# Kernel optimization log

Measured on AMD Instinct MI355X. Metric: run time of the kernel, lower is better.

Reference implementation:

```python
"""One inference step of a 2-layer hybrid decoder trunk (YOCO-style dual path).

Layer pattern (DEPTH layers, N_A = DEPTH // 2 pooling layers, then N_B = DEPTH - N_A MLA layers):
  A layer : h += pool_scale * GroupLinear(causal multi-scale mean pool(u) - u),  u = RMSNorm(h)
  B layer : h += MLA(RMSNorm(h)) attending to ONE shared compressed latent + rotary key,
            computed once from the stream after the last A layer (incl. its MLP and PLE add)
  every layer then: h += W2 relu(W1 RMSNorm(h))^2 ;  h += sigmoid(RMSNorm(h) Wg) * (p[i] Wp)
  final RMSNorm.

Inputs:
  x_prompt (BATCH, SEQ, D_MODEL), x_sample (DEC_BATCH, DEC_SEQ, D_MODEL)
  p_prompt (DEPTH, BATCH, SEQ, PLE_DIM), p_sample (DEPTH, DEC_BATCH, DEC_SEQ, PLE_DIM)
  state_pool (N_A, DEC_BATCH, POOL_BUF, D_MODEL): last POOL_BUF normalised pooling inputs
  cache_latent (N_POOL_PAGES, PAGE_SIZE, KV_RANK), cache_krope (N_POOL_PAGES, PAGE_SIZE, QK_ROPE): paged
  page_table (DEC_BATCH, PAST_LEN // PAGE_SIZE) int32, then the weights.

Returns the tuple
  (y_prompt (BATCH, SEQ, D_MODEL),
   y_sample (DEC_BATCH, DEC_SEQ, D_MODEL),
   pool_prompt (N_A, BATCH, POOL_BUF, D_MODEL),
   pool_sample (N_A, DEC_BATCH, POOL_BUF, D_MODEL),
   latent_prompt (BATCH, SEQ, KV_RANK), krope_prompt (BATCH, SEQ, QK_ROPE),
   latent_sample (DEC_BATCH, DEC_SEQ, KV_RANK), krope_sample (DEC_BATCH, DEC_SEQ, QK_ROPE))
"""
import math
import jax, jax.numpy as jnp
from jax import lax

D_MODEL = 1024
BATCH = 2
SEQ = 8192
DEPTH = 2
DEC_BATCH = 128
DEC_SEQ = 8
PAST_LEN = 8192
PAGE_SIZE = 128

N_A = DEPTH // 2
N_B = DEPTH - N_A
POOL_WINDOWS = (2, 4, 8, 16)
POOL_GROUPS = 4
POOL_GC = D_MODEL // POOL_GROUPS
POOL_BUF = max(POOL_WINDOWS) - 1
N_HEADS = D_MODEL // 128
Q_RANK = 3 * D_MODEL // 8
KV_RANK = D_MODEL // 4
QK_NOPE = 128
QK_ROPE = 64
V_DIM = 128
SM_SCALE = 1.0 / math.sqrt(QK_NOPE + QK_ROPE)
ROPE_THETA = 10000.0
D_FF = 4 * D_MODEL
PLE_DIM = 256
Q_BLOCK = 128
NORM_EPS = 1e-6
NEG_INF = -1e30


def _rmsnorm(x, g):
    xf = x.astype(jnp.float32)
    y = xf * lax.rsqrt(jnp.mean(xf * xf, axis=-1, keepdims=True) + NORM_EPS)
    return (y * g.astype(jnp.float32)).astype(x.dtype)


def _rope(x, pos):
    half = x.shape[-1] // 2
    inv_freq = jnp.power(ROPE_THETA, -jnp.arange(half, dtype=jnp.float32) / half)
    ang = pos.astype(jnp.float32)[:, None] * inv_freq[None, :]
    cos = jnp.cos(ang)[:, None, :]
    sin = jnp.sin(ang)[:, None, :]
    xf = x.astype(jnp.float32)
    x1, x2 = xf[..., :half], xf[..., half:]
    return jnp.concatenate([x1 * cos - x2 * sin, x2 * cos + x1 * sin], axis=-1).astype(x.dtype)


def _pool_mixer(u, buf, start_pos, w_grp, scale):
    T = u.shape[1]
    u_ext = jnp.concatenate([buf.astype(u.dtype), u], axis=1)
    cs = jnp.cumsum(u_ext.astype(jnp.float32), axis=1)
    cs = jnp.concatenate([jnp.zeros_like(cs[:, :1]), cs], axis=1)
    end = cs[:, POOL_BUF + 1:POOL_BUF + 1 + T]
    pos = start_pos + jnp.arange(T)
    uf = u.astype(jnp.float32)
    diffs = []
    for g, w in enumerate(POOL_WINDOWS):
        sl = slice(g * POOL_GC, (g + 1) * POOL_GC)
        win = end[..., sl] - cs[:, POOL_BUF + 1 - w:POOL_BUF + 1 - w + T, sl]
        cnt = jnp.minimum(pos + 1, w).astype(jnp.float32)[None, :, None]
        diffs.append(win / cnt - uf[..., sl])
    d = jnp.stack(diffs, axis=2).astype(u.dtype)
    mixed = jnp.einsum('btgc,gcd->btgd', d, w_grp).reshape(u.shape)
    return mixed * scale, u_ext[:, -POOL_BUF:]


def _shared_kv(h, pos, norm_kv, w_dkv, kv_norm):
    ckr = _rmsnorm(h, norm_kv) @ w_dkv
    c = _rmsnorm(ckr[..., :KV_RANK], kv_norm)
    kr = _rope(ckr[..., KV_RANK:][:, :, None, :], pos)[:, :, 0, :]
    return c, kr


def _mla_queries(u, pos, w_dq, q_norm, w_uq, w_uk):
    cq = _rmsnorm(u @ w_dq, q_norm)
    q = jnp.einsum('btr,rhe->bthe', cq, w_uq)
    q_lat = jnp.einsum('bthn,rhn->bthr', q[..., :QK_NOPE], w_uk)
    return q_lat, _rope(q[..., QK_NOPE:], pos)


def _latent_attend(q_lat, q_rope, parts):
    scores = []
    for c, kr, mask in parts:
        s = (jnp.einsum('bqhr,bkr->bhqk', q_lat, c)
             + jnp.einsum('bqhe,bke->bhqk', q_rope, kr)).astype(jnp.float32) * SM_SCALE
        if mask is not None:
            s = jnp.where(mask, s, NEG_INF)
        scores.append(s)
    probs = jax.nn.softmax(jnp.concatenate(scores, axis=-1), axis=-1)
    outs = []
    off = 0
    for c, _, _ in parts:
        n = c.shape[1]
        outs.append(jnp.einsum('bhqk,bkr->bqhr', probs[..., off:off + n].astype(c.dtype), c))
        off += n
    return sum(outs[1:], outs[0])


def _prompt_attention(q_lat, q_rope, c, kr):
    b, S = q_lat.shape[:2]
    nb = S // Q_BLOCK
    k_pos = jnp.arange(S)

    def blk(args):
        ql, qr, qpos = args
        mask = k_pos[None, :] <= qpos[:, None]
        return _latent_attend(ql, qr, [(c, kr, mask)])

    def split(a):
        return jnp.moveaxis(a.reshape((b, nb, Q_BLOCK) + a.shape[2:]), 1, 0)

    out = lax.map(blk, (split(q_lat), split(q_rope), k_pos.reshape(nb, Q_BLOCK)))
    return jnp.moveaxis(out, 0, 1).reshape((b, S) + out.shape[3:])


def _trunk(x, p, pool_state, past_c, past_kr, start_pos, w):
    T = x.shape[1]
    pos = start_pos + jnp.arange(T)
    h = x
    new_pool = []
    c = kr = None
    for i in range(DEPTH):
        u = _rmsnorm(h, w['norm_mix'][i])
        if i < N_A:
            mix, buf = _pool_mixer(u, pool_state[i], start_pos, w['pool_w'][i], w['pool_scale'][i])
            new_pool.append(buf)
        else:
            j = i - N_A
            q_lat, q_rope = _mla_queries(u, pos, w['w_dq'][j], w['q_norm'][j], w['w_uq'][j], w['w_uk'])
            if past_c is None:
                att = _prompt_attention(q_lat, q_rope, c, kr)
            else:
                causal = jnp.arange(T)[None, :] <= jnp.arange(T)[:, None]
                att = _latent_attend(q_lat, q_rope, [(past_c, past_kr, None), (c, kr, causal)])
            o = jnp.einsum('bqhr,rhv->bqhv', att, w['w_uv'])
            mix = jnp.einsum('bqhv,hvd->bqd', o, w['w_o'][j])
        h = h + mix
        a = jax.nn.relu(_rmsnorm(h, w['norm_mlp'][i]) @ w['w_up'][i])
        h = h + (a * a) @ w['w_down'][i]
        gate = jax.nn.sigmoid(_rmsnorm(h, w['norm_ple'][i]) @ w['w_ple_gate'][i])
        h = h + gate * (p[i] @ w['w_ple_proj'][i])
        if i == N_A - 1:
            c, kr = _shared_kv(h, pos, w['norm_kv'], w['w_dkv'], w['kv_norm'])
    return _rmsnorm(h, w['norm_final']), jnp.stack(new_pool), c, kr


def setup_inputs(seed: int = 0) -> dict:
    key = jax.random.key(seed)
    ks = iter(jax.random.split(key, 40))
    f32 = jnp.float32

    def nrm(shape, scale=1.0):
        return jax.random.normal(next(ks), shape, f32) * scale

    def gain(shape):
        return 1.0 + 0.1 * nrm(shape)

    n_pages = PAST_LEN // PAGE_SIZE
    n_pool = (DEC_BATCH * n_pages * 5) // 4
    page_table = jax.random.permutation(next(ks), n_pool)[:DEC_BATCH * n_pages]
    page_table = page_table.reshape(DEC_BATCH, n_pages).astype(jnp.int32)
    return {
        'x_prompt': nrm((BATCH, SEQ, D_MODEL)),
        'x_sample': nrm((DEC_BATCH, DEC_SEQ, D_MODEL)),
        'p_prompt': nrm((DEPTH, BATCH, SEQ, PLE_DIM)),
        'p_sample': nrm((DEPTH, DEC_BATCH, DEC_SEQ, PLE_DIM)),
        'state_pool': nrm((N_A, DEC_BATCH, POOL_BUF, D_MODEL)),
        'cache_latent': nrm((n_pool, PAGE_SIZE, KV_RANK)),
        'cache_krope': nrm((n_pool, PAGE_SIZE, QK_ROPE)),
        'page_table': page_table,
        'norm_mix': gain((DEPTH, D_MODEL)),
        'norm_mlp': gain((DEPTH, D_MODEL)),
        'norm_ple': gain((DEPTH, D_MODEL)),
        'pool_w': nrm((N_A, POOL_GROUPS, POOL_GC, POOL_GC), POOL_GC ** -0.5),
        'pool_scale': gain((N_A, D_MODEL)),
        'norm_kv': gain((D_MODEL,)),
        'w_dkv': nrm((D_MODEL, KV_RANK + QK_ROPE), D_MODEL ** -0.5),
        'kv_norm': gain((KV_RANK,)),
        'w_uk': nrm((KV_RANK, N_HEADS, QK_NOPE), KV_RANK ** -0.5),
        'w_uv': nrm((KV_RANK, N_HEADS, V_DIM), KV_RANK ** -0.5),
        'w_dq': nrm((N_B, D_MODEL, Q_RANK), D_MODEL ** -0.5),
        'q_norm': gain((N_B, Q_RANK)),
        'w_uq': nrm((N_B, Q_RANK, N_HEADS, QK_NOPE + QK_ROPE), Q_RANK ** -0.5),
        'w_o': nrm((N_B, N_HEADS, V_DIM, D_MODEL), (N_HEADS * V_DIM) ** -0.5),
        'w_up': nrm((DEPTH, D_MODEL, D_FF), D_MODEL ** -0.5),
        'w_down': nrm((DEPTH, D_FF, D_MODEL), D_FF ** -0.5),
        'w_ple_gate': nrm((DEPTH, D_MODEL, D_MODEL), D_MODEL ** -0.5),
        'w_ple_proj': nrm((DEPTH, PLE_DIM, D_MODEL), PLE_DIM ** -0.5),
        'norm_final': gain((D_MODEL,)),
    }


def reference(x_prompt, x_sample, p_prompt, p_sample, state_pool, cache_latent, cache_krope, page_table,
              norm_mix, norm_mlp, norm_ple, pool_w, pool_scale, norm_kv, w_dkv, kv_norm, w_uk, w_uv,
              w_dq, q_norm, w_uq, w_o, w_up, w_down, w_ple_gate, w_ple_proj, norm_final):
    w = dict(norm_mix=norm_mix, norm_mlp=norm_mlp, norm_ple=norm_ple, pool_w=pool_w,
             pool_scale=pool_scale, norm_kv=norm_kv, w_dkv=w_dkv, kv_norm=kv_norm, w_uk=w_uk,
             w_uv=w_uv, w_dq=w_dq, q_norm=q_norm, w_uq=w_uq, w_o=w_o, w_up=w_up, w_down=w_down,
             w_ple_gate=w_ple_gate, w_ple_proj=w_ple_proj, norm_final=norm_final)
    zero_pool = jnp.zeros((N_A, x_prompt.shape[0], POOL_BUF, D_MODEL), x_prompt.dtype)
    y_prompt, pool_prompt, latent_prompt, krope_prompt = _trunk(
        x_prompt, p_prompt, zero_pool, None, None, 0, w)
    b = page_table.shape[0]
    n_past = page_table.shape[1] * PAGE_SIZE
    past_c = cache_latent[page_table].reshape(b, n_past, KV_RANK)
    past_kr = cache_krope[page_table].reshape(b, n_past, QK_ROPE)
    y_sample, pool_sample, latent_sample, krope_sample = _trunk(
        x_sample, p_sample, state_pool, past_c, past_kr, PAST_LEN, w)
    return (y_prompt, y_sample, pool_prompt, pool_sample, latent_prompt, krope_prompt, latent_sample, krope_sample)
```

## Files before the change

kernel.hip:

```cpp
#include <hip/hip_runtime.h>
#include <cstdio>
#include <cstdint>

#ifndef MK_N_LAUNCHES
#define MK_N_LAUNCHES 1
#endif

#define GAS __attribute__((address_space(1)))
#define LAS __attribute__((address_space(3)))
typedef unsigned short bf16_t;
typedef short bf16x8 __attribute__((ext_vector_type(8)));
typedef float f32x4 __attribute__((ext_vector_type(4)));
typedef float f32x16 __attribute__((ext_vector_type(16)));
typedef unsigned u32x2 __attribute__((ext_vector_type(2)));
typedef unsigned u32x4 __attribute__((ext_vector_type(4)));

constexpr int D = 1024, FF = 4096, PLE = 256, SEQ = 8192, NBATCH = 2, DB = 128, DS = 8;
constexpr int MP = NBATCH * SEQ;
constexpr int MS = DB * DS;
constexpr int M = MP + MS;
constexpr int KVR = 256, ROPE = 64, QR = 384, NH = 8, NOPE = 128, VD = 128, QH = NOPE + ROPE;
constexpr int NDKVQ = 768;
constexpr int PAST = 8192, PAGE = 128, NPG = PAST / PAGE;
constexpr float EPS = 1e-6f;
constexpr float SM_SCALE = 0.07216878364870322f;
constexpr float LOG2E = 1.4426950408889634f;
constexpr float CEXP = SM_SCALE * LOG2E;
constexpr int NPOS = PAST + DS;

constexpr size_t O_Y = 0;
constexpr size_t O_PP = (size_t)M * D;
constexpr size_t O_PS = O_PP + (size_t)NBATCH * 15 * D;
constexpr size_t O_LP = O_PS + (size_t)DB * 15 * D;
constexpr size_t O_KP = O_LP + (size_t)MP * KVR;
constexpr size_t O_LS = O_KP + (size_t)MP * ROPE;
constexpr size_t O_KS = O_LS + (size_t)MS * KVR;
constexpr size_t O_END = O_KS + (size_t)MS * ROPE;

constexpr size_t al256(size_t x) { return (x + 255) / 256 * 256; }
constexpr size_t WS_CTL = 0, CTL_BYTES = 1u << 20;
constexpr size_t WS_WPOOL = CTL_BYTES;
constexpr size_t WS_WUP   = WS_WPOOL + al256((size_t)1024 * 256 * 2);
constexpr size_t WS_WDOWN = WS_WUP   + al256((size_t)2 * FF * D * 2);
constexpr size_t WS_WGATE = WS_WDOWN + al256((size_t)2 * FF * D * 2);
constexpr size_t WS_WPROJ = WS_WGATE + al256((size_t)2 * D * D * 2);
constexpr size_t WS_WDKVQ = WS_WPROJ + al256((size_t)2 * D * PLE * 2);
constexpr size_t WS_WUQ   = WS_WDKVQ + al256((size_t)NDKVQ * D * 2);
constexpr size_t WS_WUKT  = WS_WUQ   + al256((size_t)NH * QH * QR * 2);
constexpr size_t WS_WUVT  = WS_WUKT  + al256((size_t)1024 * 256 * 2);
constexpr size_t WS_WUKB  = WS_WUVT  + al256((size_t)1024 * 256 * 2);
constexpr size_t WS_WO    = WS_WUKB  + al256((size_t)1024 * 256 * 2);
constexpr size_t WS_CS    = WS_WO    + al256((size_t)D * D * 2);
constexpr size_t WS_RSTD0 = WS_CS    + al256((size_t)NPOS * 64 * 4);
constexpr size_t WS_DBUF  = WS_RSTD0 + al256((size_t)M * 4);
constexpr size_t WS_PB    = WS_DBUF  + al256((size_t)M * D * 2);
constexpr size_t WS_HBA   = WS_PB    + al256((size_t)2 * M * PLE * 2);
constexpr size_t WS_HBB   = WS_HBA   + al256((size_t)M * D * 2);
constexpr size_t WS_SSQ   = WS_HBB   + al256((size_t)M * D * 2);
constexpr size_t WS_ABUF  = WS_SSQ   + al256((size_t)6 * M * 16 * 4);
constexpr size_t WS_PROJ  = WS_ABUF  + al256((size_t)M * FF * 2);
constexpr size_t WS_RAW   = WS_PROJ  + al256((size_t)2 * M * D * 2);
constexpr size_t WS_CB    = WS_RAW   + al256((size_t)M * NDKVQ * 4);
constexpr size_t WS_KRBS  = WS_CB    + al256((size_t)M * KVR * 2);
constexpr size_t WS_CQB   = WS_KRBS  + al256((size_t)MS * ROPE * 2);
constexpr size_t WS_RSTDQ = WS_CQB   + al256((size_t)M * QR * 2);
constexpr size_t WS_QBUF  = WS_RSTDQ + al256((size_t)M * 4);
constexpr size_t WS_QS    = WS_QBUF  + al256((size_t)M * NH * QH * 2);
constexpr size_t WS_KFULL = WS_QS    + al256((size_t)MS * NH * 320 * 2);
constexpr size_t WS_VT    = WS_KFULL + al256((size_t)16 * SEQ * QH * 2);
constexpr size_t WS_OBUF  = WS_VT    + al256((size_t)16 * VD * SEQ * 2);
constexpr size_t WS_PART  = WS_OBUF  + al256((size_t)M * D * 2);
constexpr size_t WS_ML    = WS_PART  + al256((size_t)DB * 8 * 64 * 256 * 4);
constexpr size_t WS_END   = WS_ML    + al256((size_t)DB * 8 * 64 * 2 * 4);

constexpr int CW_BAR = 4096;

constexpr int RING_BYTES = 131072;
constexpr int LDS_BYTES = 147456;
constexpr int MISC_OFF = LDS_BYTES - 256;

typedef float f32x2 __attribute__((ext_vector_type(2)));
typedef __bf16 nbf16x2 __attribute__((ext_vector_type(2)));
__device__ __forceinline__ unsigned pk2(float lo, float hi) { const f32x2 v = {lo, hi}; return __builtin_bit_cast(unsigned, __builtin_convertvector(v, nbf16x2)); }
__device__ __forceinline__ unsigned f2bf(float f) { return pk2(f, 0.f) & 0xffffu; }
__device__ __forceinline__ float bf2f(unsigned short b) { return __builtin_bit_cast(float, ((unsigned)b) << 16); }
__device__ __forceinline__ f32x4 unpk4(u32x2 w) { f32x4 r; r.x = __builtin_bit_cast(float, w.x << 16); r.y = __builtin_bit_cast(float, w.x & 0xffff0000u); r.z = __builtin_bit_cast(float, w.y << 16); r.w = __builtin_bit_cast(float, w.y & 0xffff0000u); return r; }
__device__ __forceinline__ bf16x8 pack8(const float* v) { u32x4 w; w.x = pk2(v[0], v[1]); w.y = pk2(v[2], v[3]); w.z = pk2(v[4], v[5]); w.w = pk2(v[6], v[7]); return __builtin_bit_cast(bf16x8, w); }
__device__ __forceinline__ bf16x8 pack8v(f32x4 a, f32x4 b) { u32x4 w; w.x = pk2(a.x, a.y); w.y = pk2(a.z, a.w); w.z = pk2(b.x, b.y); w.w = pk2(b.z, b.w); return __builtin_bit_cast(bf16x8, w); }
__device__ __forceinline__ float wave_sum(float v) {
#pragma unroll
    for (int o = 1; o < 64; o <<= 1) v += __shfl_xor(v, o);
    return v;
}
__device__ __forceinline__ int crow(int r, int hi) { return (r & 3) + 8 * (r >> 2) + 4 * hi; }
#define LDS_WAIT() asm volatile("s_waitcnt lgkmcnt(0)" ::: "memory")
#define VM_WAIT() asm volatile("s_waitcnt vmcnt(0)" ::: "memory")

#define XB_TMO      128
#define XB_XCNT(j)  (256  + 64 * (j))
#define XB_XSUB(j)  (1280 + 64 * (j))
#define XB_XGEN(j)  (2304 + 64 * (j))
#define XB_TOP      3328
#define XB_TOPGEN   3392
#define XCD_BAR_WORDS 3456
#define XB_SPIN_CAP (1u << 18)
__device__ __forceinline__ unsigned xb_ld(unsigned* p)              { return __hip_atomic_load(p, __ATOMIC_RELAXED, __HIP_MEMORY_SCOPE_AGENT); }
__device__ __forceinline__ unsigned xb_add(unsigned* p, unsigned v) { return __hip_atomic_fetch_add(p, v, __ATOMIC_RELAXED, __HIP_MEMORY_SCOPE_AGENT); }
__device__ __forceinline__ unsigned xb_xcc_id() { return (unsigned)__builtin_amdgcn_s_getreg((3 << 11) | 20) & 0xFu; }
#define XB_SPIN(cond, bar) do { unsigned _sp = 0; while (cond) { __builtin_amdgcn_s_sleep(1); \
    if ((++_sp & 255u) == 0u) { if (xb_ld(&(bar)[XB_TMO])) break; if (_sp > XB_SPIN_CAP) { atomicAdd(&(bar)[XB_TMO], 1u); break; } } } } while (0)
struct XcdBarrier { unsigned* bar; unsigned x; volatile LAS unsigned* st; };
__device__ __forceinline__ XcdBarrier xcd_barrier_post(unsigned* bar, volatile LAS unsigned* st) {
    XcdBarrier b; b.bar = bar; b.x = xb_xcc_id(); b.st = st;
    if (threadIdx.x == 0) (void)xb_add(&bar[XB_XCNT(b.x)], 1u);
    return b;
}
__device__ __forceinline__ void xcd_barrier_complete(unsigned* bar, unsigned x, unsigned& nloc, unsigned& nx) {
    const unsigned G = gridDim.x * gridDim.y * gridDim.z;
    unsigned sum, cnt, mine, sp = 0u;
    for (;;) {
        sum = 0u; cnt = 0u; mine = 0u;
#pragma unroll
        for (unsigned j = 0; j < 16; ++j) { const unsigned c = xb_ld(&bar[XB_XCNT(j)]); sum += c; cnt += (c > 0u) ? 1u : 0u; mine = (j == x) ? c : mine; }
        if (sum == G) break;
        __builtin_amdgcn_s_sleep(1);
        if ((++sp & 255u) == 0u) { if (xb_ld(&bar[XB_TMO])) break; if (sp > XB_SPIN_CAP) { atomicAdd(&bar[XB_TMO], 1u); break; } }
    }
    nloc = mine > 0u ? mine : 1u; nx = cnt > 0u ? cnt : 1u;
}
__device__ __forceinline__ void xcd_barrier(const XcdBarrier& b) {
    asm volatile("s_waitcnt vmcnt(0)" ::: "memory");
    __syncthreads();
    if (threadIdx.x == 0) {
        unsigned* bar = b.bar;
        __builtin_amdgcn_s_waitcnt(0);
        unsigned nloc = b.st[0], nx = b.st[1];
        if (nloc == 0u) { xcd_barrier_complete(bar, b.x, nloc, nx); b.st[0] = nloc; b.st[1] = nx; }
        const unsigned old = xb_add(&bar[XB_XSUB(b.x)], 1u);
        const unsigned gen = old / nloc;
        if (old + 1u == (gen + 1u) * nloc) {
            __builtin_amdgcn_fence(__ATOMIC_RELEASE, "agent");
            asm volatile("s_waitcnt vmcnt(0)" ::: "memory");
            const unsigned og = xb_add(&bar[XB_TOP], 1u);
            const unsigned tg = og / nx;
            if (og + 1u == (tg + 1u) * nx) xb_add(&bar[XB_TOPGEN], 1u);
            else XB_SPIN(xb_ld(&bar[XB_TOPGEN]) == tg, bar);
            __builtin_amdgcn_fence(__ATOMIC_ACQUIRE, "agent");
            xb_add(&bar[XB_XGEN(b.x)], 1u);
            asm volatile("s_waitcnt vmcnt(0)" ::: "memory");
        } else {
            XB_SPIN(xb_ld(&bar[XB_XGEN(b.x)]) == gen, bar);
            __builtin_amdgcn_fence(__ATOMIC_ACQUIRE, "agent");
            asm volatile("s_waitcnt vmcnt(0)" ::: "memory");
        }
    }
    __syncthreads();
}

namespace pg8 {
constexpr int BM = 256, BK = 64, HALF = 128, HTB = HALF * BK * 2, STAGE_BYTES = 8 * HTB, NXCD = 8, WGM = 8;
__host__ __device__ __forceinline__ int lds_byte(int r, int c) { const int st = (r >> 4) * 2 + (c >> 5), rr = r & 15, cc = c & 31, ob = rr * 64 + cc * 2; return st * 1024 + (ob ^ (((ob >> 9) & 1) << 5)); }
__host__ __device__ __forceinline__ int perm32(int rho) { const int n = rho >> 4, i = rho & 15; return 8 * (i >> 2) + 4 * n + (i & 3); }
__host__ __device__ __forceinline__ void stage_rc(int b, int& R, int& C) { const int st = b / 1024, sb = b % 1024, swz = sb ^ (((sb >> 9) & 1) << 5); R = (st >> 1) * 16 + swz / 64; C = (st & 1) * 32 + (swz % 64) / 2; }
struct Unit { int pm, pn; };
struct Gemm { const bf16_t* A; const bf16_t* Bt; int M, N, K, lda, apn; };
struct StaticOrder {
    int nM, nN, nwg, G, c;
    __device__ __forceinline__ void init(int M, int N, int G_, int c_) { nM = M / BM; nN = N / BM; nwg = nM * nN; G = G_; c = c_; }
    __device__ __forceinline__ bool next(int i, Unit& u) const {
        const long L = (long)i * G + c; if (L >= nwg) return false;
        int wgid = (int)L; { const int q = nwg / NXCD, r = nwg % NXCD, xcd = wgid % NXCD, off = wgid / NXCD; wgid = (xcd < r ? xcd * (q + 1) : r * (q + 1) + (xcd - r) * q) + off; }
        const int nig = WGM * nN, gid = wgid / nig, fm = gid * WGM, gsz = (nM - fm) < WGM ? (nM - fm) : WGM;
        u.pm = fm + ((wgid % nig) % gsz); u.pn = (wgid % nig) / gsz; return true;
    }
};
template <class Epi>
__device__ __forceinline__ void gemm_phase(LAS unsigned char* lds, const Gemm g, const StaticOrder& S, const Epi& E) {
    const int tid = threadIdx.x, wid = __builtin_amdgcn_readfirstlane(tid >> 6), lane = tid & 63, wr = wid >> 2, wc = wid & 3, fr = lane & 15, fq = lane >> 4;
    const int K = g.K, nt = K / BK, lda = g.lda;
    unsigned voffA[2], voffB[2];
#pragma unroll
    for (int i = 0; i < 2; ++i) { int R, C; stage_rc(tid * 16 + i * 8192, R, C);
        const int Rb = Epi::PERM ? ((R & ~31) + perm32(R & 31)) : R;
        voffA[i] = (unsigned)(R * lda + C) * 2u; voffB[i] = (unsigned)(Rb * K + C) * 2u; }
    const size_t kstep = (size_t)(BK * 2);
    const size_t hstepA = (size_t)HALF * lda * 2, hstepB = (size_t)HALF * K * 2;
    const size_t tstepA = 2 * hstepA, tstepB = 2 * hstepB, pnA = (size_t)g.apn * 2;
    const unsigned ldsw = (unsigned)wid * 1024u;
    const int aoff = lds_byte(wr * 64 + fr, fq * 8), boff = lds_byte(wc * 32 + fr, fq * 8);
#define PG8_SA(b, h) (((b) * 2 + (h)) * HTB)
#define PG8_SB(b, h) ((4 + (b) * 2 + (h)) * HTB)
#define PG8_STAGE(bufoff, gbase, voff) do { _Pragma("unroll") for (int _i = 0; _i < 2; ++_i) \
        __builtin_amdgcn_global_load_lds((const unsigned*)((const char*)(gbase) + (voff)[_i]), (LAS unsigned*)(lds + (bufoff) + ldsw + _i * 8192), 16, 0, 0); } while (0)
#define PG8_LDA(dst, b, h) do { _Pragma("unroll") for (int m = 0; m < 4; ++m) _Pragma("unroll") for (int k = 0; k < 2; ++k) dst[m][k] = *(const LAS bf16x8*)(lds + PG8_SA(b, h) + aoff + m * 2048 + k * 1024); } while (0)
#define PG8_LDB(dst, b, h) do { _Pragma("unroll") for (int n = 0; n < 2; ++n) _Pragma("unroll") for (int k = 0; k < 2; ++k) dst[n][k] = *(const LAS bf16x8*)(lds + PG8_SB(b, h) + boff + n * 2048 + k * 1024); } while (0)
#define PG8_MMA(ai, bj, At, Bt) do { __builtin_amdgcn_s_setprio(1); _Pragma("unroll") for (int m = 0; m < 4; ++m) _Pragma("unroll") for (int n = 0; n < 2; ++n) _Pragma("unroll") for (int k = 0; k < 2; ++k) \
        acc[ai][bj][m][n] = __builtin_amdgcn_mfma_f32_16x16x32_bf16(Bt[n][k], At[m][k], acc[ai][bj][m][n], 0, 0, 0); __builtin_amdgcn_s_setprio(0); } while (0)
#define PG8_WAIT_V(n) asm volatile("s_waitcnt vmcnt(" #n ")" ::: "memory")
#define PG8_WAIT_L(n) asm volatile("s_waitcnt lgkmcnt(" #n ")" ::: "memory")
#define PG8_BAR __builtin_amdgcn_s_barrier()
#define PG8_SCHED __builtin_amdgcn_sched_barrier(0)
    Unit cur, nxt; int ui = 0;
    if (!S.next(0, cur)) return;
    f32x4 acc[2][2][4][2];
#pragma unroll
    for (int a = 0; a < 2; ++a)
#pragma unroll
        for (int b = 0; b < 2; ++b)
#pragma unroll
            for (int m = 0; m < 4; ++m)
#pragma unroll
                for (int n = 0; n < 2; ++n) acc[a][b][m][n] = (f32x4){0.f, 0.f, 0.f, 0.f};
    bf16x8 At[4][2], B0[2][2], B1[2][2];
    const char* cA = (const char*)g.A + (size_t)cur.pm * tstepA + (size_t)cur.pn * pnA; const char* cB = (const char*)g.Bt + (size_t)cur.pn * tstepB;
    PG8_STAGE(PG8_SB(0, 0), cB, voffB); PG8_STAGE(PG8_SB(0, 1), cB + hstepB, voffB); PG8_STAGE(PG8_SA(0, 0), cA, voffA); PG8_STAGE(PG8_SA(0, 1), cA + hstepA, voffA);
    if (wr == 1) PG8_BAR;
    PG8_WAIT_V(2); PG8_BAR;
    PG8_STAGE(PG8_SB(1, 0), cB + kstep, voffB); PG8_STAGE(PG8_SA(1, 0), cA + kstep, voffA); PG8_STAGE(PG8_SB(1, 1), cB + hstepB + kstep, voffB);
    PG8_WAIT_V(6); PG8_BAR;
    for (;;) {
        const bool has_next = S.next(ui + 1, nxt);
        const char* nA = has_next ? (const char*)g.A + (size_t)nxt.pm * tstepA + (size_t)nxt.pn * pnA : cA; const char* nB = has_next ? (const char*)g.Bt + (size_t)nxt.pn * tstepB : cB;
#pragma unroll 1
        for (int t = 0; t < nt; t += 2) {
            const bool last = (t == nt - 2);
            const char* a1 = cA + (size_t)(t + 1) * kstep;
            const char* a2 = last ? nA : cA + (size_t)(t + 2) * kstep; const char* b2 = last ? nB : cB + (size_t)(t + 2) * kstep;
            const char* a3 = a2 + kstep; const char* b3 = b2 + kstep;
            PG8_LDB(B0, 0, 0); PG8_LDB(B1, 0, 1); PG8_SCHED; PG8_LDA(At, 0, 0); PG8_STAGE(PG8_SA(1, 1), a1 + hstepA, voffA);
            PG8_WAIT_V(8); PG8_WAIT_L(0); PG8_BAR; PG8_MMA(0, 0, At, B0); PG8_MMA(0, 1, At, B1); PG8_BAR; PG8_SCHED;
            PG8_LDA(At, 0, 1); PG8_STAGE(PG8_SB(0, 0), b2, voffB); PG8_STAGE(PG8_SB(0, 1), b2 + hstepB, voffB); PG8_STAGE(PG8_SA(0, 0), a2, voffA);
            PG8_WAIT_V(8); PG8_WAIT_L(0); PG8_BAR; PG8_MMA(1, 0, At, B0); PG8_MMA(1, 1, At, B1); PG8_BAR; PG8_SCHED;
            PG8_LDB(B0, 1, 0); PG8_LDB(B1, 1, 1); PG8_SCHED; PG8_LDA(At, 1, 0); PG8_STAGE(PG8_SA(0, 1), a2 + hstepA, voffA);
            PG8_WAIT_V(8); PG8_WAIT_L(0); PG8_BAR; PG8_MMA(0, 0, At, B0); PG8_MMA(0, 1, At, B1); PG8_BAR; PG8_SCHED;
            PG8_LDA(At, 1, 1); PG8_STAGE(PG8_SB(1, 0), b3, voffB); PG8_STAGE(PG8_SB(1, 1), b3 + hstepB, voffB); PG8_STAGE(PG8_SA(1, 0), a3, voffA);
            PG8_WAIT_V(8); PG8_WAIT_L(0); PG8_BAR; PG8_MMA(1, 0, At, B0); PG8_MMA(1, 1, At, B1); PG8_BAR; PG8_SCHED;
        }
        if (wr == 0) PG8_BAR;
        E(acc, cur, wr, wc, fr, fq);
        if (!has_next) break;
#pragma unroll
        for (int a = 0; a < 2; ++a)
#pragma unroll
            for (int b = 0; b < 2; ++b)
#pragma unroll
                for (int m = 0; m < 4; ++m)
#pragma unroll
                    for (int n = 0; n < 2; ++n) acc[a][b][m][n] = (f32x4){0.f, 0.f, 0.f, 0.f};
        cur = nxt; cA = nA; cB = nB; ++ui;
        if (wr == 1) PG8_BAR;
    }
    PG8_WAIT_V(0);
    PG8_BAR;
#undef PG8_SA
#undef PG8_SB
#undef PG8_STAGE
#undef PG8_LDA
#undef PG8_LDB
#undef PG8_MMA
#undef PG8_WAIT_V
#undef PG8_WAIT_L
#undef PG8_BAR
#undef PG8_SCHED
}
}

struct Params { const float* in[27]; float* out; unsigned char* ws; int ph_lo, ph_hi; };
enum { I_XP = 0, I_XS, I_PP, I_PS, I_SPOOL, I_CLAT, I_CKR, I_PT, I_NMIX, I_NMLP, I_NPLE, I_POOLW, I_POOLSC, I_NKV, I_WDKV, I_KVN, I_WUK, I_WUV, I_WDQ, I_QN, I_WUQ, I_WO, I_WUP, I_WDOWN, I_WGATE, I_WPROJ, I_NFIN };

__device__ __forceinline__ void load_rstd(const float* ssq, const pg8::Unit& u, int wr, int fr, int fq, float (&rs)[2][4]) {
#pragma unroll
    for (int ai = 0; ai < 2; ++ai)
#pragma unroll
        for (int m = 0; m < 4; ++m) {
            const int row = u.pm * 256 + ai * 128 + wr * 64 + m * 16 + fr;
            const f32x4 a = ((const f32x4*)(ssq + (size_t)row * 16))[fq];
            float t = (a.x + a.y) + (a.z + a.w);
            t += __shfl_xor(t, 16); t += __shfl_xor(t, 32);
            rs[ai][m] = 1.0f / sqrtf(t * (1.0f / 1024.0f) + EPS);
        }
}
template <int MODE> struct EpiH {
    static constexpr bool PERM = true;
    const float* xp; const float* xs; const float* scale; const float* ssq_in; const bf16_t* proj;
    const bf16_t* hb_in; bf16_t* hb; float* ssq_out;
    __device__ __forceinline__ void operator()(const f32x4 (&acc)[2][2][4][2], const pg8::Unit& u, int wr, int wc, int fr_in, int fq_in) const {
        int fr = fr_in, fq = fq_in; asm volatile("" : "+v"(fr), "+v"(fq));
        float rs[2][4];
        if (MODE == 2) load_rstd(ssq_in, u, wr, fr, fq, rs);
        const int col0 = u.pn * 256 + wc * 32 + 8 * fq;
#pragma unroll
        for (int ai = 0; ai < 2; ++ai)
#pragma unroll
            for (int m = 0; m < 4; ++m) {
                const int row = u.pm * 256 + ai * 128 + wr * 64 + m * 16 + fr;
                float sq = 0.f;
#pragma unroll
                for (int bj = 0; bj < 2; ++bj) {
                    const int col = col0 + bj * 128;
                    f32x4 b0, b1;
                    if (MODE == 0) { const float* xr = (row < MP ? xp + (size_t)row * D : xs + (size_t)(row - MP) * D) + col; b0 = *(const f32x4*)xr; b1 = *(const f32x4*)(xr + 4); }
                    else { const u32x4 hv = *(const u32x4*)(hb_in + (size_t)row * D + col); b0 = unpk4((u32x2){hv.x, hv.y}); b1 = unpk4((u32x2){hv.z, hv.w}); }
                    const f32x4 a0 = acc[ai][bj][m][0], a1 = acc[ai][bj][m][1]; f32x4 o0, o1;
                    if (MODE == 0) { o0 = b0 + *(const f32x4*)(scale + col) * a0; o1 = b1 + *(const f32x4*)(scale + col + 4) * a1; }
                    else if (MODE == 1) { o0 = b0 + a0; o1 = b1 + a1; }
                    else { const u32x4 pv = *(const u32x4*)(proj + (size_t)row * D + col); const f32x4 p0 = unpk4((u32x2){pv.x, pv.y}), p1 = unpk4((u32x2){pv.z, pv.w}); const float r = rs[ai][m];
                        f32x4 g0, g1;
                        g0.x = 1.0f / (1.0f + __expf(-r * a0.x)); g0.y = 1.0f / (1.0f + __expf(-r * a0.y)); g0.z = 1.0f / (1.0f + __expf(-r * a0.z)); g0.w = 1.0f / (1.0f + __expf(-r * a0.w));
                        g1.x = 1.0f / (1.0f + __expf(-r * a1.x)); g1.y = 1.0f / (1.0f + __expf(-r * a1.y)); g1.z = 1.0f / (1.0f + __expf(-r * a1.z)); g1.w = 1.0f / (1.0f + __expf(-r * a1.w));
                        o0 = b0 + g0 * p0; o1 = b1 + g1 * p1; }
                    u32x4 w; w.x = pk2(o0.x, o0.y); w.y = pk2(o0.z, o0.w); w.z = pk2(o1.x, o1.y); w.w = pk2(o1.z, o1.w);
                    *(u32x4*)(hb + (size_t)row * D + col) = w;
                    sq += ((o0.x * o0.x + o0.y * o0.y) + (o0.z * o0.z + o0.w * o0.w)) + ((o1.x * o1.x + o1.y * o1.y) + (o1.z * o1.z + o1.w * o1.w));
                }
                sq += __shfl_xor(sq, 16); sq += __shfl_xor(sq, 32);
                if (fq == 0) ssq_out[(size_t)row * 16 + u.pn * 4 + wc] = sq;
                asm volatile("" ::: "memory");
            }
    }
};
struct EpiUp {
    static constexpr bool PERM = true;
    const float* ssq_in; bf16_t* abuf;
    __device__ __forceinline__ void operator()(const f32x4 (&acc)[2][2][4][2], const pg8::Unit& u, int wr, int wc, int fr_in, int fq_in) const {
        int fr = fr_in, fq = fq_in; asm volatile("" : "+v"(fr), "+v"(fq));
        float rs[2][4]; load_rstd(ssq_in, u, wr, fr, fq, rs);
        const int col0 = u.pn * 256 + wc * 32 + 8 * fq;
#pragma unroll
        for (int ai = 0; ai < 2; ++ai)
#pragma unroll
            for (int m = 0; m < 4; ++m) {
                const int row = u.pm * 256 + ai * 128 + wr * 64 + m * 16 + fr; const float r = rs[ai][m];
#pragma unroll
                for (int bj = 0; bj < 2; ++bj) {
                    f32x4 a = acc[ai][bj][m][0] * r, c = acc[ai][bj][m][1] * r;
                    a.x = fmaxf(a.x, 0.f); a.y = fmaxf(a.y, 0.f); a.z = fmaxf(a.z, 0.f); a.w = fmaxf(a.w, 0.f);
                    c.x = fmaxf(c.x, 0.f); c.y = fmaxf(c.y, 0.f); c.z = fmaxf(c.z, 0.f); c.w = fmaxf(c.w, 0.f);
                    u32x4 w; w.x = pk2(a.x * a.x, a.y * a.y); w.y = pk2(a.z * a.z, a.w * a.w); w.z = pk2(c.x * c.x, c.y * c.y); w.w = pk2(c.z * c.z, c.w * c.w);
                    *(u32x4*)(abuf + (size_t)row * FF + col0 + bj * 128) = w;
                }
            }
    }
};
template <int MODE> struct EpiF32 {
    static constexpr bool PERM = false;
    float* C; int ldc; const float* aux;
    __device__ __forceinline__ void operator()(const f32x4 (&acc)[2][2][4][2], const pg8::Unit& u, int wr, int wc, int fr_in, int fq_in) const {
        int fr = fr_in, fq = fq_in; asm volatile("" : "+v"(fr), "+v"(fq));
        float rs[2][4];
        if (MODE == 1) load_rstd(aux, u, wr, fr, fq, rs);
        const int col0 = u.pn * 256 + wc * 32 + 4 * fq;
#pragma unroll
        for (int ai = 0; ai < 2; ++ai)
#pragma unroll
            for (int m = 0; m < 4; ++m) {
                const int row = u.pm * 256 + ai * 128 + wr * 64 + m * 16 + fr;
                const float r = (MODE == 1) ? rs[ai][m] : (MODE == 2 ? aux[row] : 1.0f);
#pragma unroll
                for (int bj = 0; bj < 2; ++bj)
#pragma unroll
                    for (int n = 0; n < 2; ++n) *(f32x4*)(C + (size_t)row * ldc + col0 + bj * 128 + n * 16) = acc[ai][bj][m][n] * r;
            }
    }
};
struct EpiBf {
    static constexpr bool PERM = true;
    bf16_t* C; int ldc;
    __device__ __forceinline__ void operator()(const f32x4 (&acc)[2][2][4][2], const pg8::Unit& u, int wr, int wc, int fr_in, int fq_in) const {
        int fr = fr_in, fq = fq_in; asm volatile("" : "+v"(fr), "+v"(fq));
        const int col0 = u.pn * 256 + wc * 32 + 8 * fq;
#pragma unroll
        for (int ai = 0; ai < 2; ++ai)
#pragma unroll
            for (int m = 0; m < 4; ++m) {
                const int row = u.pm * 256 + ai * 128 + wr * 64 + m * 16 + fr;
#pragma unroll
                for (int bj = 0; bj < 2; ++bj) { const f32x4 a = acc[ai][bj][m][0], c = acc[ai][bj][m][1]; u32x4 w; w.x = pk2(a.x, a.y); w.y = pk2(a.z, a.w); w.z = pk2(c.x, c.y); w.w = pk2(c.z, c.w);
                    *(u32x4*)(C + (size_t)row * ldc + col0 + bj * 128) = w; }
            }
    }
};
__host__ __device__ __forceinline__ int qperm(int c) { const int e = c % QH; if (e < NOPE) return c; const int r = e - NOPE, i = r & 31, sec = r >> 5; return c - e + NOPE + 32 * (i >> 4) + 16 * sec + (i & 15); }
struct EpiQ {
    static constexpr bool PERM = false;
    const float* rstdq; const float* cs; bf16_t* qbuf; bf16_t* qs;
    __device__ __forceinline__ void operator()(const f32x4 (&acc)[2][2][4][2], const pg8::Unit& u, int wr, int wc, int fr_in, int fq_in) const {
        int fr = fr_in, fq = fq_in; asm volatile("" : "+v"(fr), "+v"(fq));
        const bool smp = u.pm >= MP / 256;
#pragma unroll
        for (int ai = 0; ai < 2; ++ai)
#pragma unroll
            for (int m = 0; m < 4; ++m) {
                const int row = u.pm * 256 + ai * 128 + wr * 64 + m * 16 + fr; const float r = rstdq[row]; const int pos = smp ? PAST + ((row - MP) & 7) : (row & (SEQ - 1));
                bf16_t* qrow = qbuf + (size_t)row * (NH * QH);
#pragma unroll
                for (int bj = 0; bj < 2; ++bj) {
                    const int Gi = u.pn * 8 + bj * 4 + wc, hh = Gi / 6, gi = Gi - hh * 6;
                    if (gi < 4) {
#pragma unroll
                        for (int n = 0; n < 2; ++n) { const f32x4 a = acc[ai][bj][m][n] * r; u32x2 w; w.x = pk2(a.x, a.y); w.y = pk2(a.z, a.w);
                            *(u32x2*)(qrow + Gi * 32 + n * 16 + 4 * fq) = w; }
                    } else {
                        const int i0 = 16 * (gi - 4) + 4 * fq;
                        const f32x4 x1 = acc[ai][bj][m][0] * r, x2 = acc[ai][bj][m][1] * r;
                        const f32x4 cn = *(const f32x4*)(cs + (size_t)pos * 64 + i0), sn = *(const f32x4*)(cs + (size_t)pos * 64 + 32 + i0);
                        const f32x4 o1 = x1 * cn - x2 * sn, o2 = x2 * cn + x1 * sn;
                        u32x2 w1, w2; w1.x = pk2(o1.x, o1.y); w1.y = pk2(o1.z, o1.w); w2.x = pk2(o2.x, o2.y); w2.y = pk2(o2.z, o2.w);
                        bf16_t* qd = smp ? qs + ((size_t)(row - MP) * NH + hh) * 320 + KVR : qrow + hh * QH + NOPE;
                        *(u32x2*)(qd + i0) = w1; *(u32x2*)(qd + 32 + i0) = w2;
                    }
                }
                asm volatile("" ::: "memory");
            }
    }
};
struct EpiKup {
    static constexpr bool PERM = true;
    bf16_t* kfull;
    __device__ __forceinline__ void operator()(const f32x4 (&acc)[2][2][4][2], const pg8::Unit& u, int wr, int wc, int fr_in, int fq_in) const {
        int fr = fr_in, fq = fq_in; asm volatile("" : "+v"(fr), "+v"(fq));
        const int col0 = u.pn * 256 + wc * 32 + 8 * fq;
#pragma unroll
        for (int ai = 0; ai < 2; ++ai)
#pragma unroll
            for (int m = 0; m < 4; ++m) {
                const int row = u.pm * 256 + ai * 128 + wr * 64 + m * 16 + fr; const int b = row >> 13, t = row & (SEQ - 1);
#pragma unroll
                for (int bj = 0; bj < 2; ++bj) { const int col = col0 + bj * 128; const int h = col >> 7, nn = col & 127; const f32x4 a = acc[ai][bj][m][0], c = acc[ai][bj][m][1];
                    u32x4 w; w.x = pk2(a.x, a.y); w.y = pk2(a.z, a.w); w.z = pk2(c.x, c.y); w.w = pk2(c.z, c.w);
                    *(u32x4*)(kfull + ((size_t)(b * NH + h) * SEQ + t) * QH + nn) = w; }
                asm volatile("" ::: "memory");
            }
    }
};
struct EpiVup {
    static constexpr bool PERM = true;
    bf16_t* vt;
    __device__ __forceinline__ void operator()(const f32x4 (&acc)[2][2][4][2], const pg8::Unit& u, int wr, int wc, int fr_in, int fq_in) const {
        int fr = fr_in, fq = fq_in; asm volatile("" : "+v"(fr), "+v"(fq));
        const int col0 = u.pn * 256 + wc * 32 + 8 * fq;
#pragma unroll
        for (int ai = 0; ai < 2; ++ai)
#pragma unroll
            for (int m = 0; m < 4; ++m) {
                const int row = u.pm * 256 + ai * 128 + wr * 64 + m * 16 + fr; const int h = row >> 7, v = row & 127;
#pragma unroll
                for (int bj = 0; bj < 2; ++bj) { const int col = col0 + bj * 128; const int b = col >> 13, t = col & (SEQ - 1); const f32x4 a = acc[ai][bj][m][0], c = acc[ai][bj][m][1];
                    u32x4 w; w.x = pk2(a.x, a.y); w.y = pk2(a.z, a.w); w.z = pk2(c.x, c.y); w.w = pk2(c.z, c.w);
                    *(u32x4*)(vt + ((size_t)(b * NH + h) * VD + v) * SEQ + t) = w; }
                asm volatile("" ::: "memory");
            }
    }
};

struct SgALoadBf { const bf16_t* A; int lda;
    __device__ __forceinline__ bf16x8 operator()(int row, int k) const { return *(const bf16x8*)(A + (size_t)row * lda + k); } };
struct SgALoadComb { const float* parto; const float* ml;
    __device__ __forceinline__ bf16x8 operator()(int row, int k) const {
        const int b = row >> 3, tok = row & 7, h = k >> 7, v = k & 127, q = tok * 8 + h;
        const float* m0p = ml + ((size_t)(b * 2 + 0) * 64 + q) * 2; const float* m1p = ml + ((size_t)(b * 2 + 1) * 64 + q) * 2;
        const float m0 = m0p[0], l0 = m0p[1], m1 = m1p[0], l1 = m1p[1], mx = fmaxf(m0, m1);
        float w0 = __builtin_amdgcn_exp2f(m0 - mx), w1 = __builtin_amdgcn_exp2f(m1 - mx); const float inv = 1.0f / (w0 * l0 + w1 * l1); w0 *= inv; w1 *= inv;
        const float* p0 = parto + ((size_t)(b * 2 + 0) * 64 + q) * 128 + v; const float* p1 = parto + ((size_t)(b * 2 + 1) * 64 + q) * 128 + v;
        return pack8v(*(const f32x4*)p0 * w0 + *(const f32x4*)p1 * w1, *(const f32x4*)(p0 + 4) * w0 + *(const f32x4*)(p1 + 4) * w1); } };
template <int NCT, int NCG, class Epi, class ALoad>
__device__ __forceinline__ void sg_gemm_l(LAS unsigned char* lds, const ALoad& AL, int apn256, const bf16_t* __restrict__ Bt, int K, int unit, const Epi& E, int tid, int wave, int lane) {
    constexpr int KS = 8 / NCG, W = NCG * NCT * 16, G4 = W / 4;
    static_assert(KS * 64 * W * 4 <= RING_BYTES, "sg_gemm reduction buffer");
    const int mt = unit >> 4, ntile = unit & 15, m0 = mt * 64, n0 = ntile * W;
    const int cg = wave % NCG, kp = wave / NCG, fr = lane & 15, fq = lane >> 4;
    const int Kw = K / KS;
    const int arow = m0 + fr, acol = (n0 >> 8) * apn256 + kp * Kw + 8 * fq;
    const bf16_t* bp = Bt + (size_t)(n0 + cg * NCT * 16 + fr) * K + kp * Kw + 8 * fq;
    f32x4 acc[4][NCT];
#pragma unroll
    for (int m = 0; m < 4; ++m)
#pragma unroll
        for (int n = 0; n < NCT; ++n) acc[m][n] = (f32x4){0.f, 0.f, 0.f, 0.f};
#pragma unroll 4
    for (int kk = 0; kk < Kw; kk += 32) {
        bf16x8 af[4], bfr[NCT];
#pragma unroll
        for (int m = 0; m < 4; ++m) af[m] = AL(arow + 16 * m, acol + kk);
#pragma unroll
        for (int n = 0; n < NCT; ++n) bfr[n] = *(const bf16x8*)(bp + (size_t)(16 * n) * K + kk);
#pragma unroll
        for (int m = 0; m < 4; ++m)
#pragma unroll
            for (int n = 0; n < NCT; ++n) acc[m][n] = __builtin_amdgcn_mfma_f32_16x16x32_bf16(bfr[n], af[m], acc[m][n], 0, 0, 0);
    }
    LAS float* red = (LAS float*)lds;
#pragma unroll
    for (int m = 0; m < 4; ++m)
#pragma unroll
        for (int n = 0; n < NCT; ++n) { const int row = 16 * m + fr, c4 = (cg * NCT * 16 + 16 * n) / 4 + fq;
            *(LAS f32x4*)(red + (size_t)(kp * 64 + row) * W + 4 * (c4 ^ (row & 3))) = acc[m][n]; }
    __syncthreads();
    for (int it = tid; it < 64 * G4; it += 512) {
        const int row = it / G4, c4 = it % G4;
        f32x4 v = *(const LAS f32x4*)(red + (size_t)row * W + 4 * (c4 ^ (row & 3)));
#pragma unroll
        for (int p = 1; p < KS; ++p) v += *(const LAS f32x4*)(red + (size_t)(p * 64 + row) * W + 4 * (c4 ^ (row & 3)));
        if constexpr (Epi::WHOLE_TILE) *(LAS f32x4*)(red + (size_t)row * W + 4 * (c4 ^ (row & 3))) = v;
        else E(MP + m0 + row, n0 + 4 * c4, v, ntile);
    }
    if constexpr (Epi::WHOLE_TILE) {
        __syncthreads();
        for (int it = tid; it < 64 * G4; it += 512) { const int row = it / G4, c4 = it % G4; E.tile(MP + m0 + row, n0, c4, red + (size_t)row * W, row & 3); }
    }
    __syncthreads();
}
template <int NCT, int NCG, class Epi>
__device__ __forceinline__ void sg_gemm(LAS unsigned char* lds, const bf16_t* __restrict__ A, int lda, int apn256, const bf16_t* __restrict__ Bt, int K, int unit, const Epi& E, int tid, int wave, int lane) {
    const SgALoadBf AL{A, lda}; sg_gemm_l<NCT, NCG>(lds, AL, apn256, Bt, K, unit, E, tid, wave, lane);
}
__device__ __forceinline__ float row_rstd16(const float* ssq, int row) {
    const f32x4* s = (const f32x4*)(ssq + (size_t)row * 16); const f32x4 a = s[0], b = s[1], c = s[2], d = s[3];
    const float t = ((a.x + a.y) + (a.z + a.w)) + ((b.x + b.y) + (b.z + b.w)) + ((c.x + c.y) + (c.z + c.w)) + ((d.x + d.y) + (d.z + d.w));
    return 1.0f / sqrtf(t * (1.0f / 1024.0f) + EPS);
}
template <int MODE> struct SgH {
    static constexpr bool WHOLE_TILE = false;
    const float* xs; const float* scale; const float* ssq_in; const bf16_t* proj; const bf16_t* hb_in; bf16_t* hb; float* ssq_out;
    __device__ __forceinline__ void operator()(int row, int col, f32x4 a, int ntile) const {
        const f32x4 bs = (MODE == 0) ? *(const f32x4*)(xs + (size_t)(row - MP) * D + col) : unpk4(*(const u32x2*)(hb_in + (size_t)row * D + col));
        f32x4 o;
        if (MODE == 0) o = bs + *(const f32x4*)(scale + col) * a;
        else if (MODE == 1) o = bs + a;
        else { const float r = row_rstd16(ssq_in, row); const f32x4 pj = unpk4(*(const u32x2*)(proj + (size_t)row * D + col));
            f32x4 gt; gt.x = 1.0f / (1.0f + __expf(-r * a.x)); gt.y = 1.0f / (1.0f + __expf(-r * a.y)); gt.z = 1.0f / (1.0f + __expf(-r * a.z)); gt.w = 1.0f / (1.0f + __expf(-r * a.w));
            o = bs + gt * pj; }
        u32x2 w; w.x = pk2(o.x, o.y); w.y = pk2(o.z, o.w);
        *(u32x2*)(hb + (size_t)row * D + col) = w;
        float sq = (o.x * o.x + o.y * o.y) + (o.z * o.z + o.w * o.w);
        sq += __shfl_xor(sq, 1); sq += __shfl_xor(sq, 2); sq += __shfl_xor(sq, 4); sq += __shfl_xor(sq, 8);
        if ((col & 63) == 0) ssq_out[(size_t)row * 16 + ntile] = sq;
    }
};
struct SgUp {
    static constexpr bool WHOLE_TILE = false;
    const float* ssq_in; bf16_t* abuf;
    __device__ __forceinline__ void operator()(int row, int col, f32x4 a, int) const {
        const float r = row_rstd16(ssq_in, row); a = a * r;
        a.x = fmaxf(a.x, 0.f); a.y = fmaxf(a.y, 0.f); a.z = fmaxf(a.z, 0.f); a.w = fmaxf(a.w, 0.f);
        u32x2 w; w.x = pk2(a.x * a.x, a.y * a.y); w.y = pk2(a.z * a.z, a.w * a.w);
        *(u32x2*)(abuf + (size_t)row * FF + col) = w;
    }
};
template <int MODE> struct SgF32 {
    static constexpr bool WHOLE_TILE = false;
    float* C; int ldc; const float* aux;
    __device__ __forceinline__ void operator()(int row, int col, f32x4 a, int) const {
        const float r = (MODE == 1) ? row_rstd16(aux, row) : (MODE == 2 ? aux[row] : 1.0f);
        *(f32x4*)(C + (size_t)row * ldc + col) = a * r;
    }
};
struct SgBf {
    static constexpr bool WHOLE_TILE = false;
    bf16_t* C; int ldc;
    __device__ __forceinline__ void operator()(int row, int col, f32x4 a, int) const { u32x2 w; w.x = pk2(a.x, a.y); w.y = pk2(a.z, a.w); *(u32x2*)(C + (size_t)row * ldc + col) = w; }
};
struct SgQ {
    static constexpr bool WHOLE_TILE = true;
    const float* rstdq; const float* cs; bf16_t* qbuf; bf16_t* qs;
    __device__ __forceinline__ void operator()(int, int, f32x4, int) const {}
    __device__ __forceinline__ void tile(int row, int n0, int c4, const LAS float* trow, int sw) const {
        const int c = n0 + 4 * c4, hh = c / QH, e = c - hh * QH; const float r = rstdq[row];
        const f32x4 v = *(const LAS f32x4*)(trow + 4 * (c4 ^ sw)) * r;
        if (e < NOPE) { u32x2 w; w.x = pk2(v.x, v.y); w.y = pk2(v.z, v.w); *(u32x2*)(qbuf + (size_t)row * (NH * QH) + c) = w; }
        else { const int rp = e - NOPE, wi = rp & 31;
            if (wi < 16) { const int i0 = 16 * (rp >> 5) + wi, pos = PAST + ((row - MP) & 7);
                const f32x4 x2 = *(const LAS f32x4*)(trow + 4 * ((c4 + 4) ^ sw)) * r;
                const f32x4 cn = *(const f32x4*)(cs + (size_t)pos * 64 + i0), sn = *(const f32x4*)(cs + (size_t)pos * 64 + 32 + i0);
                const f32x4 o1 = v * cn - x2 * sn, o2 = x2 * cn + v * sn;
                bf16_t* qd = qs + ((size_t)(row - MP) * NH + hh) * 320 + KVR;
                u32x2 w1, w2; w1.x = pk2(o1.x, o1.y); w1.y = pk2(o1.z, o1.w); w2.x = pk2(o2.x, o2.y); w2.y = pk2(o2.z, o2.w);
                *(u32x2*)(qd + i0) = w1; *(u32x2*)(qd + 32 + i0) = w2; } }
    }
};

template <bool QPERM = false>
__device__ __forceinline__ void transpose_item(const float* W, const float* kscale, int K, int N, bf16_t* WT, int row_off, LAS float* scr, int item, int lane) {
    const int nblk = N / 32, kb = item / nblk, nb = item % nblk, k0 = 64 * kb, n0 = 32 * nb;
    { f32x4 v[8];
#pragma unroll
      for (int i = 0; i < 8; ++i) v[i] = *(const f32x4*)(W + (size_t)(k0 + (lane >> 3) + 8 * i) * N + n0 + (lane & 7) * 4);
#pragma unroll
      for (int i = 0; i < 8; ++i) { const int kk = (lane >> 3) + 8 * i; f32x4 x = v[i]; if (kscale) x = x * kscale[k0 + kk];
          LAS float* d = scr + kk * 33 + (lane & 7) * 4; d[0] = x.x; d[1] = x.y; d[2] = x.z; d[3] = x.w; } }
    LDS_WAIT(); asm volatile("" ::: "memory");
    const int c = lane & 7;
#pragma unroll
    for (int j = 0; j < 4; ++j) { const int n = (lane >> 3) + 8 * j; const LAS float* s = scr + (8 * c) * 33 + n;
        u32x4 o; o.x = pk2(s[0 * 33], s[1 * 33]); o.y = pk2(s[2 * 33], s[3 * 33]); o.z = pk2(s[4 * 33], s[5 * 33]); o.w = pk2(s[6 * 33], s[7 * 33]);
        *(u32x4*)(WT + (size_t)(row_off + (QPERM ? qperm(n0 + n) : n0 + n)) * K + k0 + 8 * c) = o; }
    LDS_WAIT(); asm volatile("" ::: "memory");
}

constexpr int AK_PITCH = 400, AK_BUF = 64 * AK_PITCH;
constexpr int AV_PITCH = 136, AV_BUF = 128 * AV_PITCH;
constexpr int AV_OFF = 2 * AK_BUF, AQ_OFF = AV_OFF + 2 * AV_BUF;
static_assert(AQ_OFF + 256 * 144 <= RING_BYTES, "attention LDS");
__device__ __forceinline__ void attn_prompt_unit(const bf16_t* __restrict__ qbuf, const bf16_t* __restrict__ Kf, const bf16_t* __restrict__ Vt, bf16_t* __restrict__ obuf,
                                                 int b, int h, int qb, LAS unsigned char* lds, int tid, int wave, int lane) {
    const int r32 = lane & 31, g = lane >> 5;
    const int t_lo = qb * 256 + wave * 32, trow = t_lo + r32;
    bf16x8 qf[8];
    { const bf16_t* qp = qbuf + (size_t)(b * SEQ + trow) * (NH * QH) + h * QH + 8 * g;
      __syncthreads();
#pragma unroll
      for (int ks = 8; ks < 12; ++ks) *(LAS bf16x8*)(lds + AQ_OFF + (wave * 32 + r32) * 144 + (2 * (ks - 8) + g) * 16) = *(const bf16x8*)(qp + 16 * ks);
#pragma unroll
      for (int ks = 0; ks < 8; ++ks) qf[ks] = *(const bf16x8*)(qp + 16 * ks);
#pragma unroll
      for (int ks = 0; ks < 8; ++ks) asm volatile("" : "+v"(qf[ks])); }
    f32x16 O[4];
#pragma unroll
    for (int i = 0; i < 4; ++i)
#pragma unroll
        for (int j = 0; j < 16; ++j) O[i][j] = 0.f;
    float mrun = -1e30f, lrun = 0.f;
    const bf16_t* Kb = Kf + (size_t)(b * NH + h) * SEQ * QH;
    const bf16_t* Vb = Vt + (size_t)(b * NH + h) * VD * SEQ;
    const int NT = (qb + 1) * 4;
    int kl_off[3], vl_off[2]; size_t vg_off[2];
#pragma unroll
    for (int e = 0; e < 3; ++e) kl_off[e] = (tid >> 3) * AK_PITCH + ((tid & 7) + 8 * e) * 16;
#pragma unroll
    for (int e = 0; e < 2; ++e) { const int c = tid + 512 * e; vl_off[e] = AV_OFF + (c >> 3) * AV_PITCH + (c & 7) * 16; vg_off[e] = (size_t)(c >> 3) * SEQ + (c & 7) * 8; }
    u32x4 kst[3], vst[2];
#define AT_LOAD(j) do { _Pragma("unroll") for (int e = 0; e < 3; ++e) kst[e] = *(const u32x4*)(Kb + (size_t)(64 * (j) + (tid >> 3)) * QH + ((tid & 7) + 8 * e) * 8); \
                        _Pragma("unroll") for (int e = 0; e < 2; ++e) vst[e] = *(const u32x4*)(Vb + vg_off[e] + 64 * (j)); } while (0)
#define AT_WRITE(buf) do { _Pragma("unroll") for (int e = 0; e < 3; ++e) *(LAS u32x4*)(lds + (buf) * AK_BUF + kl_off[e]) = kst[e]; \
                           _Pragma("unroll") for (int e = 0; e < 2; ++e) { *(LAS u32x2*)(lds + (buf) * AV_BUF + vl_off[e]) = (u32x2){vst[e].x, vst[e].y}; *(LAS u32x2*)(lds + (buf) * AV_BUF + vl_off[e] + 8) = (u32x2){vst[e].z, vst[e].w}; } } while (0)
    AT_LOAD(0); AT_WRITE(0);
    __syncthreads();
    for (int j = 0; j < NT; ++j) {
        const int buf = j & 1;
        if (j + 1 < NT) AT_LOAD(j + 1);
        if (64 * j <= t_lo + 31) {
            f32x16 S0, S1;
#pragma unroll
            for (int i = 0; i < 16; ++i) { S0[i] = 0.f; S1[i] = 0.f; }
            const LAS unsigned char* kl = lds + buf * AK_BUF + r32 * AK_PITCH + g * 16;
            const LAS unsigned char* ql = lds + AQ_OFF + (wave * 32 + r32) * 144 + g * 16;
            bf16x8 ka[3][2], qr_[3];
#define AT_KLD(ks) do { ka[(ks) % 3][0] = *(const LAS bf16x8*)(kl + (ks) * 32); ka[(ks) % 3][1] = *(const LAS bf16x8*)(kl + 32 * AK_PITCH + (ks) * 32); \
                        if ((ks) >= 8) qr_[(ks) % 3] = *(const LAS bf16x8*)(ql + ((ks) - 8) * 32); } while (0)
            AT_KLD(0); AT_KLD(1);
#pragma unroll
            for (int ks = 0; ks < 12; ++ks) {
                if (ks + 2 < 12) AT_KLD(ks + 2);
                __builtin_amdgcn_sched_barrier(0);
                const bf16x8 qb_ = (ks < 8) ? qf[ks < 8 ? ks : 0] : qr_[ks % 3];
                S0 = __builtin_amdgcn_mfma_f32_32x32x16_bf16(ka[ks % 3][0], qb_, S0, 0, 0, 0);
                S1 = __builtin_amdgcn_mfma_f32_32x32x16_bf16(ka[ks % 3][1], qb_, S1, 0, 0, 0);
                __builtin_amdgcn_sched_barrier(0);
            }
#undef AT_KLD
            if (64 * j + 63 > t_lo) {
                asm volatile("" ::: "memory");
#pragma unroll
                for (int i = 0; i < 16; ++i) { const int key = 64 * j + crow(i, g); if (key > trow) S0[i] = -1e30f; if (key + 32 > trow) S1[i] = -1e30f; }
            }
            float mx = S0[0];
#pragma unroll
            for (int i = 1; i < 16; ++i) mx = fmaxf(mx, S0[i]);
#pragma unroll
            for (int i = 0; i < 16; ++i) mx = fmaxf(mx, S1[i]);
            mx = fmaxf(mx, __shfl_xor(mx, 32)) * CEXP;
            if (__any(mx > mrun + 11.5f)) {
                const float mnew = fmaxf(mrun, mx), alpha = __builtin_amdgcn_exp2f(mrun - mnew);
                mrun = mnew; lrun *= alpha;
#pragma unroll
                for (int vt = 0; vt < 4; ++vt)
#pragma unroll
                    for (int i = 0; i < 16; ++i) O[vt][i] *= alpha;
            }
            float ps = 0.f;
#pragma unroll
            for (int i = 0; i < 16; ++i) { S0[i] = __builtin_amdgcn_exp2f(S0[i] * CEXP - mrun); S1[i] = __builtin_amdgcn_exp2f(S1[i] * CEXP - mrun); ps += S0[i] + S1[i]; }
            lrun += ps;
            bf16x8 pf[4];
            { float tmp[8];
#pragma unroll
              for (int s2 = 0; s2 < 4; ++s2) {
#pragma unroll
                for (int i = 0; i < 8; ++i) tmp[i] = (s2 < 2) ? S0[8 * (s2 & 1) + i] : S1[8 * (s2 & 1) + i];
                pf[s2] = pack8(tmp); } }
            const LAS unsigned char* vl = lds + AV_OFF + buf * AV_BUF + r32 * AV_PITCH + g * 8;
            u32x4 fa[4], fb[4];
#define AT_VLD(dst, vt) do { _Pragma("unroll") for (int s2 = 0; s2 < 4; ++s2) { const u32x2 lo_ = *(const LAS u32x2*)(vl + (vt) * 32 * AV_PITCH + s2 * 32), hi_ = *(const LAS u32x2*)(vl + (vt) * 32 * AV_PITCH + s2 * 32 + 16); dst[s2] = (u32x4){lo_.x, lo_.y, hi_.x, hi_.y}; } } while (0)
#define AT_VMM(src, vt) do { _Pragma("unroll") for (int s2 = 0; s2 < 4; ++s2) O[vt] = __builtin_amdgcn_mfma_f32_32x32x16_bf16(__builtin_bit_cast(bf16x8, src[s2]), pf[s2], O[vt], 0, 0, 0); } while (0)
            AT_VLD(fa, 0); AT_VLD(fb, 1); __builtin_amdgcn_sched_barrier(0);
            AT_VMM(fa, 0); __builtin_amdgcn_sched_barrier(0);
            AT_VLD(fa, 2); __builtin_amdgcn_sched_barrier(0);
            AT_VMM(fb, 1); __builtin_amdgcn_sched_barrier(0);
            AT_VLD(fb, 3); __builtin_amdgcn_sched_barrier(0);
            AT_VMM(fa, 2); __builtin_amdgcn_sched_barrier(0);
            AT_VMM(fb, 3);
#undef AT_VLD
#undef AT_VMM
        }
        if (j + 1 < NT) AT_WRITE(buf ^ 1);
        __syncthreads();
    }
#undef AT_LOAD
#undef AT_WRITE
    const float ltot = lrun + __shfl_xor(lrun, 32), inv = 1.0f / ltot;
    bf16_t* op = obuf + (size_t)(b * SEQ + trow) * D + h * VD + 4 * g;
#pragma unroll
    for (int vt = 0; vt < 4; ++vt)
#pragma unroll
        for (int jq = 0; jq < 4; ++jq) {
            u32x2 w; w.x = pk2(O[vt][4 * jq] * inv, O[vt][4 * jq + 1] * inv); w.y = pk2(O[vt][4 * jq + 2] * inv, O[vt][4 * jq + 3] * inv);
            *(u32x2*)(op + 32 * vt + 8 * jq) = w;
        }
}

typedef short s16x4 __attribute__((ext_vector_type(4)));
constexpr int SA_KR = 32768, SA_BUF = 32768 + 64 * 144, SA_QR = 2 * SA_BUF, SA_QI = SA_QR + 64 * 144, SA_QI_PITCH = 528, SA_OI = 69632;
static_assert(SA_OI >= 65536 + 1024 && SA_OI + 64 * SA_QI_PITCH <= MISC_OFF, "O image");
static_assert(SA_QI + 64 * SA_QI_PITCH <= MISC_OFF, "sample attention LDS");
__device__ __forceinline__ int sa_off(int row, int ch) { return 256 * row + 16 * (ch ^ (((row & 3) << 2) | ((row >> 2) & 3))); }
__device__ __forceinline__ void sattn_item(const Params& P, int b, int half, LAS unsigned char* lds, int tid, int wave, int lane) {
    unsigned char* ws = P.ws;
    const int r32 = lane & 31, g = lane >> 5;
    const bool is_cmp = wave < 4;
    const int qt = wave & 1, kb = (wave >> 1) & 1;
    const int ptv = ((const int*)P.in[I_PT])[b * NPG + half * 32 + (lane & 31)];
    const float* clat = P.in[I_CLAT]; const float* ckr = P.in[I_CKR];
#define SA_LOAD(S, h) do { const int pg_ = __builtin_amdgcn_readlane(ptv, (h) >> 2); const size_t prow_ = (size_t)pg_ * PAGE + (((h) & 3) << 5); \
        const char* lat_ = (const char*)(clat + prow_ * KVR); const char* kro_ = (const char*)(ckr + prow_ * ROPE); \
        _Pragma("unroll") for (int e = 0; e < 4; ++e) { S[2 * e] = *(const f32x4*)(lat_ + glb[e]); S[2 * e + 1] = *(const f32x4*)(lat_ + glb[e] + 16); } \
        S[8] = *(const f32x4*)(kro_ + grb); S[9] = *(const f32x4*)(kro_ + grb + 16); } while (0)
#define SA_WRITE(S, bufo, hh) do { \
        _Pragma("unroll") for (int e = 0; e < 4; ++e) *(LAS bf16x8*)(lds + (bufo) + llb[e][hh]) = pack8v(S[2 * e], S[2 * e + 1]); \
        *(LAS bf16x8*)(lds + (bufo) + lrb[hh]) = pack8v(S[8], S[9]); asm volatile("" ::: "memory"); } while (0)
    __syncthreads();
    *(LAS u32x4*)(lds + SA_QR + (tid >> 3) * 144 + (tid & 7) * 16) = *(const u32x4*)((const bf16_t*)(ws + WS_QS) + ((size_t)b * 64 + (tid >> 3)) * 320 + KVR + (tid & 7) * 8);
    {
      const bf16_t* qn = (const bf16_t*)(ws + WS_QBUF) + (size_t)(MP + b * DS + (r32 & 7)) * (NH * QH) + wave * QH + 8 * g;
      bf16x8 an[8];
#pragma unroll
      for (int ks = 0; ks < 8; ++ks) { u32x4 z = {0u, 0u, 0u, 0u}; if (r32 < DS) z = *(const u32x4*)(qn + 16 * ks); an[ks] = __builtin_bit_cast(bf16x8, z); }
      const bf16_t* wk = (const bf16_t*)(ws + WS_WUKB) + (size_t)r32 * 1024 + wave * NOPE + 8 * g;
#pragma unroll 2
      for (int nt = 0; nt < 8; ++nt) {
          f32x16 acc;
#pragma unroll
          for (int i = 0; i < 16; ++i) acc[i] = 0.f;
#pragma unroll
          for (int ks = 0; ks < 8; ++ks) acc = __builtin_amdgcn_mfma_f32_32x32x16_bf16(an[ks], *(const bf16x8*)(wk + (size_t)(32 * nt) * 1024 + 16 * ks), acc, 0, 0, 0);
#pragma unroll
          for (int i = 0; i < 4; ++i) *(LAS bf16_t*)(lds + SA_QI + ((i + 4 * g) * 8 + wave) * SA_QI_PITCH + (32 * nt + r32) * 2) = (bf16_t)f2bf(acc[i]);
      } }
    __syncthreads();
#define SA_KLD(ks) do { const int o0_ = ((ks) < 16) ? (((ks) >> 3) * 16384 + krow + 32 * (((ks) & 7) ^ (x_ >> 1))) : (krope + 32 * ((ks) - 16)); \
        ka_[(ks) & 3] = *(const LAS bf16x8*)(kb_ + o0_); \
        qa_[(ks) & 3] = ((ks) < 16) ? *(const LAS bf16x8*)(qil + 32 * (ks)) : *(const LAS bf16x8*)(qrl + 32 * ((ks) - 16)); } while (0)
#define SA_VLD(dst, vt) do { const LAS unsigned char* vb_ = kb_ + ((vt) >> 2) * 16384 + 8192 * kb; \
        const int c0_ = 4 * ((vt) & 3) + 2 * vsub + (p_ >> 1); \
        const int blo_ = 256 * (4 * gg + q_) + 16 * (c0_ ^ ((q_ << 2) | gg)) + 8 * (p_ & 1); \
        const int bhi_ = 256 * (4 * gg + q_ + 8) + 16 * (c0_ ^ ((q_ << 2) | (gg + 2))) + 8 * (p_ & 1); \
        _Pragma("unroll") for (int s2 = 0; s2 < 2; ++s2) { \
            const s16x4 lo_ = __builtin_amdgcn_ds_read_tr16_b64_v4i16((LAS s16x4*)(vb_ + blo_ + 4096 * s2)); \
            const s16x4 hi_ = __builtin_amdgcn_ds_read_tr16_b64_v4i16((LAS s16x4*)(vb_ + bhi_ + 4096 * s2)); \
            dst[s2] = (bf16x8){lo_[0], lo_[1], lo_[2], lo_[3], hi_[0], hi_[1], hi_[2], hi_[3]}; } } while (0)
#define SA_VMM(src, vt) do { _Pragma("unroll") for (int s2 = 0; s2 < 2; ++s2) O[vt] = __builtin_amdgcn_mfma_f32_32x32x16_bf16(src[s2], pf[s2], O[vt], 0, 0, 0); } while (0)
#define SA_COMPUTE(j, bufo) do { \
        const LAS unsigned char* kb_ = lds + (bufo); \
        f32x16 S0; \
        _Pragma("unroll") for (int i = 0; i < 16; ++i) S0[i] = 0.f; \
        int r32v = r32; asm volatile("" : "+v"(r32v)); \
        const int x_ = ((r32v & 3) << 2) | ((r32v >> 2) & 3); \
        const int krow = 256 * (r32v + 32 * kb) + 16 * ((g ^ x_) & 1), krope = SA_KR + (r32v + 32 * kb) * 144 + g * 16; \
        const LAS unsigned char* qrl = lds + SA_QR + (32 * qt + r32v) * 144 + g * 16; const LAS unsigned char* qil = lds + SA_QI + (32 * qt + r32v) * SA_QI_PITCH + g * 16; \
        bf16x8 ka_[4], qa_[4]; \
        SA_KLD(0); SA_KLD(1); SA_KLD(2); \
        _Pragma("unroll") for (int ks = 0; ks < 20; ++ks) { \
            if (ks + 3 < 20) SA_KLD(ks + 3); \
            __builtin_amdgcn_sched_barrier(0); \
            S0 = __builtin_amdgcn_mfma_f32_32x32x16_bf16(ka_[ks & 3], qa_[ks & 3], S0, 0, 0, 0); \
            __builtin_amdgcn_sched_barrier(0); } \
        if ((j) == 64) { const int tok = (32 * qt + r32) >> 3; asm volatile("" ::: "memory"); \
            _Pragma("unroll") for (int i = 0; i < 16; ++i) { const int key = 32 * kb + crow(i, g); if (key > tok || key >= DS) S0[i] = -1e30f; } } \
        float mx = S0[0]; \
        _Pragma("unroll") for (int i = 1; i < 16; ++i) mx = fmaxf(mx, S0[i]); \
        mx = fmaxf(mx, __shfl_xor(mx, 32)) * CEXP; \
        if (__any(mx > mrun + 11.5f)) { const float mnew = fmaxf(mrun, mx), alpha = __builtin_amdgcn_exp2f(mrun - mnew); mrun = mnew; lrun *= alpha; \
            _Pragma("unroll") for (int vt = 0; vt < 8; ++vt) _Pragma("unroll") for (int i = 0; i < 16; ++i) O[vt][i] *= alpha; } \
        int lnv = lane; asm volatile("" : "+v"(lnv)); \
        const int li = lnv & 15, q_ = li >> 2, p_ = li & 3, vsub = (lnv >> 4) & 1, gg = lnv >> 5; \
        bf16x8 fa_[2], fb_[2]; \
        SA_VLD(fa_, 0); SA_VLD(fb_, 1);                        \
        float ps = 0.f; \
        _Pragma("unroll") for (int i = 0; i < 16; ++i) { S0[i] = __builtin_amdgcn_exp2f(S0[i] * CEXP - mrun); ps += S0[i]; } \
        lrun += ps; \
        bf16x8 pf[2]; \
        { float tmp[8]; \
          _Pragma("unroll") for (int s2 = 0; s2 < 2; ++s2) { \
            _Pragma("unroll") for (int i = 0; i < 8; ++i) tmp[i] = S0[8 * s2 + i]; \
            pf[s2] = pack8(tmp); } } \
        __builtin_amdgcn_sched_barrier(0); \
        SA_VMM(fa_, 0); __builtin_amdgcn_sched_barrier(0); SA_VLD(fa_, 2); __builtin_amdgcn_sched_barrier(0); \
        SA_VMM(fb_, 1); __builtin_amdgcn_sched_barrier(0); SA_VLD(fb_, 3); __builtin_amdgcn_sched_barrier(0); \
        SA_VMM(fa_, 2); __builtin_amdgcn_sched_barrier(0); SA_VLD(fa_, 4); __builtin_amdgcn_sched_barrier(0); \
        SA_VMM(fb_, 3); __builtin_amdgcn_sched_barrier(0); SA_VLD(fb_, 5); __builtin_amdgcn_sched_barrier(0); \
        SA_VMM(fa_, 4); __builtin_amdgcn_sched_barrier(0); SA_VLD(fa_, 6); __builtin_amdgcn_sched_barrier(0); \
        SA_VMM(fb_, 5); __builtin_amdgcn_sched_barrier(0); SA_VLD(fb_, 7); __builtin_amdgcn_sched_barrier(0); \
        SA_VMM(fa_, 6); __builtin_amdgcn_sched_barrier(0); \
        SA_VMM(fb_, 7); } while (0)
#define SA_LOADER(j, SX, SY, bufn) do { \
        if ((j) + 1 < 64) { SA_WRITE(SX, bufn, 0); if (2 * (j) + 6 < 128) SA_LOAD(SX, 2 * (j) + 6); SA_WRITE(SY, bufn, 1); if (2 * (j) + 7 < 128) SA_LOAD(SY, 2 * (j) + 7); } \
        else if ((j) + 1 == 64 && half == 1) { \
            const char* cbn = (const char*)((const bf16_t*)(ws + WS_CB) + (size_t)(MP + b * DS) * KVR); const char* krn = (const char*)((const bf16_t*)(ws + WS_KRBS) + (size_t)(b * DS) * ROPE); \
            const int lz_ = tid - 256; \
            _Pragma("unroll") for (int hh = 0; hh < 2; ++hh) { \
                _Pragma("unroll") for (int e = 0; e < 4; ++e) { const int key = ((lz_ + 256 * e) >> 5) + 32 * hh; u32x4 z = {0u, 0u, 0u, 0u}; if (key < DS) z = *(const u32x4*)(cbn + (glb[e] >> 1)); *(LAS u32x4*)(lds + (bufn) + llb[e][hh]) = z; } \
                { const int key = (lz_ >> 3) + 32 * hh; u32x4 z = {0u, 0u, 0u, 0u}; if (key < DS) z = *(const u32x4*)(krn + (grb >> 1)); *(LAS u32x4*)(lds + (bufn) + lrb[hh]) = z; } } } } while (0)
#define SA_BAR() do { asm volatile("s_waitcnt lgkmcnt(0)" ::: "memory"); __builtin_amdgcn_s_barrier(); asm volatile("" ::: "memory"); } while (0)
    float* ml = (float*)(ws + WS_ML) + (size_t)(b * 2 + half) * 64 * 2;
    if (is_cmp) {
        SA_BAR();
        f32x16 O[8];
#pragma unroll
        for (int vt = 0; vt < 8; ++vt)
#pragma unroll
            for (int i = 0; i < 16; ++i) O[vt][i] = 0.f;
        float mrun = -1e30f, lrun = 0.f;
        int bo = 0;
        for (int j = 0; j < 64; ++j) {
            SA_COMPUTE(j, bo);
            bo = SA_BUF - bo;
            SA_BAR();
        }
        if (half == 1) { SA_COMPUTE(64, bo); SA_BAR(); }
        LAS float* xo = (LAS float*)(lds + qt * 32768); LAS float* xm = (LAS float*)(lds + 65536 + qt * 512);
        if (kb == 1) { xm[2 * lane] = mrun; xm[2 * lane + 1] = lrun;
#pragma unroll
            for (int vt = 0; vt < 8; ++vt)
#pragma unroll
                for (int i = 0; i < 16; ++i) xo[(vt * 16 + i) * 64 + lane] = O[vt][i]; }
        SA_BAR();
        if (kb == 0) {
            const float m1 = xm[2 * lane], l1 = xm[2 * lane + 1], mm = fmaxf(mrun, m1);
            const float a0 = __builtin_amdgcn_exp2f(mrun - mm), a1 = __builtin_amdgcn_exp2f(m1 - mm);
            const float ll = lrun * a0 + l1 * a1, lt = ll + __shfl_xor(ll, 32);
            const int q = 32 * qt + r32;
            if (g == 0) { ml[q * 2] = mm; ml[q * 2 + 1] = lt; }
#pragma unroll
            for (int vt = 0; vt < 8; ++vt) {
                float o[16];
#pragma unroll
                for (int i = 0; i < 16; ++i) o[i] = O[vt][i] * a0 + xo[(vt * 16 + i) * 64 + lane] * a1;
#pragma unroll
                for (int jq = 0; jq < 4; ++jq) { u32x2 w; w.x = pk2(o[4 * jq], o[4 * jq + 1]); w.y = pk2(o[4 * jq + 2], o[4 * jq + 3]);
                    *(LAS u32x2*)(lds + SA_OI + q * SA_QI_PITCH + (32 * vt + 8 * jq + 4 * g) * 2) = w; }
            }
        }
    } else {
        unsigned glb[4], llb[4][2], grb, lrb[2];
        { const int lz_ = tid - 256;
#pragma unroll
          for (int e = 0; e < 4; ++e) { const int gi = lz_ + 256 * e, key = gi >> 5, cg = gi & 31; glb[e] = (unsigned)(key * KVR + cg * 8) * 4u;
#pragma unroll
              for (int hh = 0; hh < 2; ++hh) llb[e][hh] = (unsigned)((cg >> 4) * 16384 + sa_off(key + 32 * hh, cg & 15)); }
          grb = (unsigned)((lz_ >> 3) * ROPE + (lz_ & 7) * 8) * 4u;
#pragma unroll
          for (int hh = 0; hh < 2; ++hh) lrb[hh] = (unsigned)(SA_KR + ((lz_ >> 3) + 32 * hh) * 144 + (lz_ & 7) * 16); }
        f32x4 s0[10], s1[10], s2[10], s3[10];
        SA_LOAD(s0, 0); SA_LOAD(s1, 1); SA_LOAD(s2, 2); SA_LOAD(s3, 3);
        SA_WRITE(s0, 0, 0); SA_LOAD(s0, 4); SA_WRITE(s1, 0, 1); SA_LOAD(s1, 5);
        SA_BAR();
        for (int j = 0; j < 64; j += 2) {
            SA_LOADER(j, s2, s3, SA_BUF);
            SA_BAR();
            SA_LOADER(j + 1, s0, s1, 0);
            SA_BAR();
        }
        if (half == 1) SA_BAR();
        SA_BAR();
    }
#undef SA_BAR
#undef SA_LOAD
#undef SA_WRITE
#undef SA_COMPUTE
#undef SA_KLD
#undef SA_VLD
#undef SA_VMM
#undef SA_LOADER

    float* parto = (float*)(ws + WS_PART) + (size_t)(b * 2 + half) * 64 * 128;
    __syncthreads();
    { bf16x8 ao[16];
#pragma unroll
      for (int ks = 0; ks < 16; ++ks) { u32x4 z = {0u, 0u, 0u, 0u}; if (r32 < DS) z = *(const LAS u32x4*)(lds + SA_OI + (r32 * 8 + wave) * SA_QI_PITCH + (16 * ks + 8 * g) * 2); ao[ks] = __builtin_bit_cast(bf16x8, z); }
      const bf16_t* wv = (const bf16_t*)(ws + WS_WUVT) + (size_t)(wave * VD + r32) * KVR + 8 * g;
#pragma unroll 2
      for (int nt = 0; nt < 4; ++nt) {
          f32x16 acc;
#pragma unroll
          for (int i = 0; i < 16; ++i) acc[i] = 0.f;
#pragma unroll
          for (int ks = 0; ks < 16; ++ks) acc = __builtin_amdgcn_mfma_f32_32x32x16_bf16(ao[ks], *(const bf16x8*)(wv + (size_t)(32 * nt) * KVR + 16 * ks), acc, 0, 0, 0);
#pragma unroll
          for (int i = 0; i < 4; ++i) parto[(size_t)((i + 4 * g) * 8 + wave) * 128 + 32 * nt + r32] = acc[i];
      } }
}

template <int W>
__device__ __forceinline__ void pool_chunk(const float* __restrict__ xr, int rvb, f32x4 gn, int col, int t0, bf16_t* __restrict__ drow) {
    f32x4 ring[W - 1]; f32x4 sum = {0.f, 0.f, 0.f, 0.f};
#pragma unroll
    for (int i = W - 1; i >= 1; --i) { f32x4 u = {0.f, 0.f, 0.f, 0.f};
        if (t0 - i >= 0) u = *(const f32x4*)(xr - (size_t)i * D + col) * __builtin_bit_cast(float, __builtin_amdgcn_readlane(rvb, 15 - i));
        ring[(W - 1 - i) % (W - 1)] = u; sum += u; }
#pragma unroll
    for (int r = 0; r < 16; ++r) {
        const f32x4 u = *(const f32x4*)(xr + (size_t)r * D + col) * __builtin_bit_cast(float, __builtin_amdgcn_readlane(rvb, 15 + r));
        sum += u;
        const int t = t0 + r; const float icnt = 1.0f / (float)((t + 1) < W ? (t + 1) : W);
        const f32x4 dd = (sum * icnt - u) * gn;
        u32x2 o; o.x = pk2(dd.x, dd.y); o.y = pk2(dd.z, dd.w);
        *(u32x2*)(drow + (size_t)r * D + col) = o;
        sum -= ring[r % (W - 1)]; ring[r % (W - 1)] = u;
    }
}
constexpr int NPH = 17;
__global__ void __launch_bounds__(512, 2) yoco_fwd(Params P) {
    extern __shared__ __attribute__((aligned(16))) unsigned char lds_raw[];
    LAS unsigned char* lds = (LAS unsigned char*)lds_raw;
    volatile LAS unsigned* MISC = (volatile LAS unsigned*)(lds + MISC_OFF);
    const int tid = threadIdx.x, lane = tid & 63, wave = __builtin_amdgcn_readfirstlane(tid >> 6);
    const int G = gridDim.x; const int bx = blockIdx.x; const int vcu = (G % 8 == 0) ? (bx % 8) * (G / 8) + bx / 8 : bx;
    unsigned char* ws = P.ws; float* out = P.out;
    for (int u = tid; u < 64; u += 512) MISC[u] = 0u;
    __syncthreads();
    XcdBarrier bar; bar.bar = (unsigned*)(ws + WS_CTL) + CW_BAR; bar.x = 0; bar.st = nullptr;
    if (MK_N_LAUNCHES == 1) bar = xcd_barrier_post((unsigned*)(ws + WS_CTL) + CW_BAR, MISC + 8);
    const int lo = P.ph_lo, hi = P.ph_hi;
#ifndef PH_MASK
#define PH_MASK 0xFFFFFFFFu
#endif
#define IN(k) (((PH_MASK >> (k)) & 1u) && lo <= (k) && (k) < hi)
#define SEAM(k) do { if (IN(k) && IN((k) + 1)) xcd_barrier(bar); } while (0)
#define SEAM2(k, kn) do { if (IN(k) && IN(kn)) xcd_barrier(bar); } while (0)
    const int gw = vcu * 8 + wave, NGW = G * 8;
    const int gtid = vcu * 512 + tid, NGT = G * 512;

#define wpool ((bf16_t*)(ws + WS_WPOOL))
#define wup ((bf16_t*)(ws + WS_WUP))
#define wdown ((bf16_t*)(ws + WS_WDOWN))
#define wgate ((bf16_t*)(ws + WS_WGATE))
#define wproj ((bf16_t*)(ws + WS_WPROJ))
#define wdkvq ((bf16_t*)(ws + WS_WDKVQ))
#define wuq ((bf16_t*)(ws + WS_WUQ))
#define wukt ((bf16_t*)(ws + WS_WUKT))
#define wuvt ((bf16_t*)(ws + WS_WUVT))
#define wukb ((bf16_t*)(ws + WS_WUKB))
#define wo ((bf16_t*)(ws + WS_WO))
#define cs ((float*)(ws + WS_CS))
#define rstd0 ((float*)(ws + WS_RSTD0))
#define dbuf ((bf16_t*)(ws + WS_DBUF))
#define pb ((bf16_t*)(ws + WS_PB))
#define hbA ((bf16_t*)(ws + WS_HBA))
#define hbB ((bf16_t*)(ws + WS_HBB))
#define ssq ((float*)(ws + WS_SSQ))
#define abuf ((bf16_t*)(ws + WS_ABUF))
#define proj ((bf16_t*)(ws + WS_PROJ))
#define raw ((float*)(ws + WS_RAW))
#define cb ((bf16_t*)(ws + WS_CB))
#define krbs ((bf16_t*)(ws + WS_KRBS))
#define cqb ((bf16_t*)(ws + WS_CQB))
#define rstdq ((float*)(ws + WS_RSTDQ))
#define qbuf ((bf16_t*)(ws + WS_QBUF))
#define qs ((bf16_t*)(ws + WS_QS))
#define kfull ((bf16_t*)(ws + WS_KFULL))
#define vt ((bf16_t*)(ws + WS_VT))
#define obuf ((bf16_t*)(ws + WS_OBUF))
    constexpr size_t SSQ_V = (size_t)M * 16;

    if (IN(0)) {
        LAS float* scr = (LAS float*)(lds + wave * 16384);
        int it = gw;
#define TI(W_, ks_, K_, N_, WT_, ro_) { const int n_items = ((K_) / 64) * ((N_) / 32); for (; it < n_items; it += NGW) transpose_item(W_, ks_, K_, N_, WT_, ro_, scr, it, lane); it -= n_items; }
        TI(P.in[I_POOLW] + 0 * 65536, nullptr, 256, 256, wpool, 0) TI(P.in[I_POOLW] + 1 * 65536, nullptr, 256, 256, wpool, 256)
        TI(P.in[I_POOLW] + 2 * 65536, nullptr, 256, 256, wpool, 512) TI(P.in[I_POOLW] + 3 * 65536, nullptr, 256, 256, wpool, 768)
        TI(P.in[I_WUP], P.in[I_NMLP], D, FF, wup, 0) TI(P.in[I_WUP] + (size_t)D * FF, P.in[I_NMLP] + D, D, FF, wup + (size_t)FF * D, 0)
        TI(P.in[I_WDOWN], nullptr, FF, D, wdown, 0) TI(P.in[I_WDOWN] + (size_t)D * FF, nullptr, FF, D, wdown + (size_t)FF * D, 0)
        TI(P.in[I_WGATE], P.in[I_NPLE], D, D, wgate, 0) TI(P.in[I_WGATE] + (size_t)D * D, P.in[I_NPLE] + D, D, D, wgate + (size_t)D * D, 0)
        TI(P.in[I_WPROJ], nullptr, PLE, D, wproj, 0) TI(P.in[I_WPROJ] + (size_t)PLE * D, nullptr, PLE, D, wproj + (size_t)PLE * D, 0)
        TI(P.in[I_WDKV], P.in[I_NKV], D, 320, wdkvq, 0) TI(P.in[I_WDQ], P.in[I_NMIX] + D, D, QR, wdkvq, 320)
        { const int n_items = (QR / 64) * (NH * QH / 32); for (; it < n_items; it += NGW) transpose_item<true>(P.in[I_WUQ], P.in[I_QN], QR, NH * QH, wuq, 0, scr, it, lane); it -= n_items; }
        TI(P.in[I_WUK], nullptr, KVR, 1024, wukt, 0) TI(P.in[I_WUV], nullptr, KVR, 1024, wuvt, 0)
        TI(P.in[I_WO], nullptr, D, D, wo, 0)
#undef TI
        for (int i = gtid; i < 64 * D / 8; i += NGT) *(u32x4*)(wdkvq + (size_t)704 * D + (size_t)i * 8) = (u32x4){0u, 0u, 0u, 0u};
        for (int i = gtid; i < 256 * 1024 / 8; i += NGT) { const f32x4 a = *(const f32x4*)(P.in[I_WUK] + (size_t)i * 8), c = *(const f32x4*)(P.in[I_WUK] + (size_t)i * 8 + 4); *(bf16x8*)(wukb + (size_t)i * 8) = pack8v(a, c); }
        for (int i = gtid; i < NPOS * 32; i += NGT) { const int pos = i >> 5, f = i & 31; const double inv = exp2(-(double)f * (13.287712379549449 / 32.0)); const double ang = (double)pos * inv;
            double sn, cn; sincos(ang, &sn, &cn); cs[(size_t)pos * 64 + f] = (float)cn; cs[(size_t)pos * 64 + 32 + f] = (float)sn; }
        for (int i = gtid; i < 2 * M * PLE / 8; i += NGT) { const int li = i / (M * PLE / 8), r8 = i % (M * PLE / 8); const size_t e = (size_t)r8 * 8; const int row = (int)(e / PLE), c = (int)(e % PLE);
            const float* src = row < MP ? P.in[I_PP] + ((size_t)li * MP + row) * PLE + c : P.in[I_PS] + ((size_t)li * MS + (row - MP)) * PLE + c;
            *(bf16x8*)(pb + ((size_t)li * M + row) * PLE + c) = pack8v(*(const f32x4*)src, *(const f32x4*)(src + 4)); }
        for (int row0 = gw; row0 < M; row0 += 2 * NGW) {
            f32x4 v[2][4];
#pragma unroll
            for (int rr = 0; rr < 2; ++rr) { const int row = row0 + rr * NGW; if (row < M) { const float* xr = row < MP ? P.in[I_XP] + (size_t)row * D : P.in[I_XS] + (size_t)(row - MP) * D;
#pragma unroll
                for (int j = 0; j < 4; ++j) v[rr][j] = ((const f32x4*)xr)[lane + 64 * j]; } }
#pragma unroll
            for (int rr = 0; rr < 2; ++rr) { const int row = row0 + rr * NGW; if (row < M) {
                float s = 0.f;
#pragma unroll
                for (int j = 0; j < 4; ++j) s += (v[rr][j].x * v[rr][j].x + v[rr][j].y * v[rr][j].y) + (v[rr][j].z * v[rr][j].z + v[rr][j].w * v[rr][j].w);
                const float rstd = 1.0f / sqrtf(wave_sum(s) * (1.0f / D) + EPS);
                if (lane == 0) rstd0[row] = rstd;
                float* po = nullptr;
                if (row < MP) { const int b = row >> 13, t = row & (SEQ - 1); if (t >= SEQ - 15) po = out + O_PP + ((size_t)b * 15 + (t - (SEQ - 15))) * D; }
                else { const int rs_ = row - MP, b = rs_ >> 3, t = rs_ & 7; po = out + O_PS + ((size_t)b * 15 + 7 + t) * D; }
                if (po) {
#pragma unroll
                    for (int j = 0; j < 4; ++j) { const f32x4 gn = ((const f32x4*)P.in[I_NMIX])[lane + 64 * j]; ((f32x4*)po)[lane + 64 * j] = v[rr][j] * rstd * gn; } }
            } }
        }
        for (int i = gtid; i < DB * 7 * D / 4; i += NGT) { const int b = i / (7 * D / 4), r = (i / (D / 4)) % 7, c = i % (D / 4);
            ((f32x4*)(out + O_PS + ((size_t)b * 15 + r) * D))[c] = ((const f32x4*)(P.in[I_SPOOL] + ((size_t)b * 15 + 8 + r) * D))[c]; }
    }
    SEAM2(0, 2);
    if (IN(2)) {
#ifndef SUBM
#define SUBM 7
#endif
        { SgH<0> E{P.in[I_XS], P.in[I_POOLSC], nullptr, nullptr, nullptr, hbA, ssq + 0 * SSQ_V};
          for (int u = vcu; u < 256; u += G) {
              const int mt = u >> 4, gq = (u & 15) >> 2, w = 2 << gq, col = 256 * gq + 4 * lane, bs = mt * 8 + wave;
              const float* sp = P.in[I_SPOOL] + (size_t)bs * 15 * D; const float* xs0 = P.in[I_XS] + (size_t)(bs * DS) * D;
              const float rv = (lane < DS) ? rstd0[MP + bs * DS + lane] : 0.f;
              const f32x4 gn = *(const f32x4*)(P.in[I_NMIX] + col);
#pragma unroll
              for (int t = 0; t < DS; ++t) {
                  const f32x4 u0 = *(const f32x4*)(xs0 + (size_t)t * D + col) * __shfl(rv, t); f32x4 sum = u0, hist = {0.f, 0.f, 0.f, 0.f};
#pragma unroll
                  for (int i = 1; i < 16; ++i) if (i < w) { const int tt = t - i;
                      if (tt >= 0) sum += *(const f32x4*)(xs0 + (size_t)tt * D + col) * __shfl(rv, tt >= 0 ? tt : 0);
                      else hist += *(const f32x4*)(sp + (size_t)(15 + tt) * D + col); }
                  const f32x4 dd = (sum * gn + hist) / (float)w - u0 * gn;
                  u32x2 o; o.x = pk2(dd.x, dd.y); o.y = pk2(dd.z, dd.w);
                  *(u32x2*)(dbuf + (size_t)(MP + bs * DS + t) * D + col) = o;
              }
              asm volatile("s_waitcnt vmcnt(0)" ::: "memory"); __syncthreads();
              sg_gemm<4, 1>(lds, dbuf + (size_t)MP * D, D, 256, wpool, 256, u, E, tid, wave, lane); } }
        { SgBf E{proj, D};
          for (int u = vcu; u < 256; u += G) sg_gemm<4, 1>(lds, pb + (size_t)MP * PLE, PLE, 0, wproj, PLE, u, E, tid, wave, lane); }
        { SgBf E{proj + (size_t)M * D, D};
          for (int u = vcu; u < 256; u += G) sg_gemm<4, 1>(lds, pb + (size_t)(M + MP) * PLE, PLE, 0, wproj + (size_t)PLE * D, PLE, u, E, tid, wave, lane); }
        if (SUBM & 1) { pg8::Gemm g{dbuf, wpool, MP, D, 256, D, 256}; pg8::StaticOrder S; S.init(MP, D, G, bx);
          {
            pg8::Unit uu;
            for (int i = 0; S.next(i, uu); ++i) {
#pragma unroll 1
                for (int cc = 0; cc < 2; ++cc) {
                    const int row0 = uu.pm * 256 + (2 * wave + cc) * 16, t0 = row0 & (SEQ - 1), col = 256 * uu.pn + 4 * lane;
                    const float rv = (lane < 31 && t0 - 15 + lane >= 0) ? rstd0[row0 - 15 + lane] : 0.f;
                    const int rvb = __builtin_bit_cast(int, rv);
                    const float* xr = P.in[I_XP] + (size_t)row0 * D; bf16_t* dr = dbuf + (size_t)row0 * D; const f32x4 gn = *(const f32x4*)(P.in[I_NMIX] + col);
                    if (uu.pn == 0) pool_chunk<2>(xr, rvb, gn, col, t0, dr); else if (uu.pn == 1) pool_chunk<4>(xr, rvb, gn, col, t0, dr);
                    else if (uu.pn == 2) pool_chunk<8>(xr, rvb, gn, col, t0, dr); else pool_chunk<16>(xr, rvb, gn, col, t0, dr);
                } }
            asm volatile("s_waitcnt vmcnt(0)" ::: "memory"); __syncthreads(); }
          EpiH<0> E{P.in[I_XP], P.in[I_XS], P.in[I_POOLSC], nullptr, nullptr, nullptr, hbA, ssq + 0 * SSQ_V};
          pg8::gemm_phase(lds, g, S, E); }
        if (SUBM & 2) { pg8::Gemm g{pb, wproj, MP, D, PLE, PLE, 0}; pg8::StaticOrder S; S.init(MP, D, G, bx);
          EpiBf E{proj, D};
          pg8::gemm_phase(lds, g, S, E); }
        if (SUBM & 4) { pg8::Gemm g{pb + (size_t)M * PLE, wproj + (size_t)PLE * D, MP, D, PLE, PLE, 0}; pg8::StaticOrder S; S.init(MP, D, G, bx);
          EpiBf E{proj + (size_t)M * D, D};
          pg8::gemm_phase(lds, g, S, E); }
    }
    SEAM(2);
    if (IN(3)) {
        { SgUp E{ssq + 0 * SSQ_V, abuf}; for (int u = vcu; u < 256; u += G) sg_gemm<4, 4>(lds, hbA + (size_t)MP * D, D, 0, wup, D, u, E, tid, wave, lane); }
        pg8::Gemm g{hbA, wup, MP, FF, D, D, 0}; pg8::StaticOrder S; S.init(MP, FF, G, bx); EpiUp E{ssq + 0 * SSQ_V, abuf}; pg8::gemm_phase(lds, g, S, E); }
    SEAM(3);
    if (IN(4)) {
        { SgH<1> E{nullptr, nullptr, nullptr, nullptr, hbA, hbB, ssq + 1 * SSQ_V}; for (int u = vcu; u < 256; u += G) sg_gemm<4, 1>(lds, abuf + (size_t)MP * FF, FF, 0, wdown, FF, u, E, tid, wave, lane); }
        pg8::Gemm g{abuf, wdown, MP, D, FF, FF, 0}; pg8::StaticOrder S; S.init(MP, D, G, bx);
        EpiH<1> E{nullptr, nullptr, nullptr, nullptr, nullptr, hbA, hbB, ssq + 1 * SSQ_V}; pg8::gemm_phase(lds, g, S, E); }
    SEAM(4);
    if (IN(5)) {
        { SgH<2> E{nullptr, nullptr, ssq + 1 * SSQ_V, proj, hbB, hbA, ssq + 2 * SSQ_V}; for (int u = vcu; u < 256; u += G) sg_gemm<4, 1>(lds, hbB + (size_t)MP * D, D, 0, wgate, D, u, E, tid, wave, lane); }
        pg8::Gemm g{hbB, wgate, MP, D, D, D, 0}; pg8::StaticOrder S; S.init(MP, D, G, bx);
        EpiH<2> E{nullptr, nullptr, nullptr, ssq + 1 * SSQ_V, proj, hbB, hbA, ssq + 2 * SSQ_V}; pg8::gemm_phase(lds, g, S, E); }
    SEAM(5);
    if (IN(6)) {
        pg8::Gemm g{hbA, wdkvq, M, NDKVQ, D, D, 0}; pg8::StaticOrder S; S.init(M, NDKVQ, G, bx); EpiF32<1> E{raw, NDKVQ, ssq + 2 * SSQ_V}; pg8::gemm_phase(lds, g, S, E); }
    SEAM(6);
    if (IN(7)) {
        const f32x4 kvn = ((const f32x4*)P.in[I_KVN])[lane];
        for (int row0 = 2 * gw; row0 < M; row0 += 2 * NGW) {
            f32x4 c4[2], k1[2], k2[2], cn_[2], sn_[2]; f32x2 q2[2][3];
            const int l8 = lane & 7, hh = lane >> 3;
#pragma unroll
            for (int e = 0; e < 2; ++e) { const int row = row0 + e; const float* rr = raw + (size_t)row * NDKVQ;
                const int pos = row < MP ? (row & (SEQ - 1)) : PAST + ((row - MP) & 7);
                c4[e] = ((const f32x4*)rr)[lane];
                k1[e] = *(const f32x4*)(rr + 256 + 4 * l8); k2[e] = *(const f32x4*)(rr + 288 + 4 * l8);
                cn_[e] = *(const f32x4*)(cs + (size_t)pos * 64 + 4 * l8); sn_[e] = *(const f32x4*)(cs + (size_t)pos * 64 + 32 + 4 * l8);
#pragma unroll
                for (int k = 0; k < 3; ++k) q2[e][k] = *(const f32x2*)(rr + 320 + 2 * lane + 128 * k); }
#pragma unroll
            for (int e = 0; e < 2; ++e) { const int row = row0 + e; const bool isp = row < MP;
                const float sc = wave_sum((c4[e].x * c4[e].x + c4[e].y * c4[e].y) + (c4[e].z * c4[e].z + c4[e].w * c4[e].w));
                const float rc = 1.0f / sqrtf(sc * (1.0f / KVR) + EPS);
                const f32x4 cn = c4[e] * rc * kvn;
                float* lo_ = isp ? out + O_LP + (size_t)row * KVR : out + O_LS + (size_t)(row - MP) * KVR;
                ((f32x4*)lo_)[lane] = cn;
                { u32x2 o; o.x = pk2(cn.x, cn.y); o.y = pk2(cn.z, cn.w); ((u32x2*)(cb + (size_t)row * KVR))[lane] = o; }
                const f32x4 o1 = k1[e] * cn_[e] - k2[e] * sn_[e], o2 = k2[e] * cn_[e] + k1[e] * sn_[e];
                u32x2 w1, w2; w1.x = pk2(o1.x, o1.y); w1.y = pk2(o1.z, o1.w); w2.x = pk2(o2.x, o2.y); w2.y = pk2(o2.z, o2.w);
                if (hh == 0) { float* ko = isp ? out + O_KP + (size_t)row * ROPE : out + O_KS + (size_t)(row - MP) * ROPE; *(f32x4*)(ko + 4 * l8) = o1; *(f32x4*)(ko + 32 + 4 * l8) = o2;
                    if (!isp) { bf16_t* kd = krbs + (size_t)(row - MP) * ROPE; *(u32x2*)(kd + 4 * l8) = w1; *(u32x2*)(kd + 32 + 4 * l8) = w2; } }
                if (isp) { const int b = row >> 13, t = row & (SEQ - 1); bf16_t* kd = kfull + ((size_t)(b * NH + hh) * SEQ + t) * QH + NOPE; *(u32x2*)(kd + 4 * l8) = w1; *(u32x2*)(kd + 32 + 4 * l8) = w2; }
                float s = 0.f;
#pragma unroll
                for (int k = 0; k < 3; ++k) s += q2[e][k].x * q2[e][k].x + q2[e][k].y * q2[e][k].y;
                s = wave_sum(s);
                if (lane == 0) rstdq[row] = 1.0f / sqrtf(s * (1.0f / QR) + EPS);
#pragma unroll
                for (int k = 0; k < 3; ++k) *(unsigned*)(cqb + (size_t)row * QR + 2 * lane + 128 * k) = pk2(q2[e][k].x, q2[e][k].y); }
        }
    }
    SEAM(7);
    if (IN(8)) {
        if (SUBM & 1) { pg8::Gemm g{cqb, wuq, M, NH * QH, QR, QR, 0}; pg8::StaticOrder S; S.init(M, NH * QH, G, bx); EpiQ E{rstdq, cs, qbuf, qs}; pg8::gemm_phase(lds, g, S, E); }
        if (SUBM & 2) { pg8::Gemm g{cb, wukt, MP, 1024, KVR, KVR, 0}; pg8::StaticOrder S; S.init(MP, 1024, G, (bx + 128) % G); EpiKup E{kfull}; pg8::gemm_phase(lds, g, S, E); }
        if (SUBM & 4) { pg8::Gemm g{wuvt, cb, 1024, MP, KVR, KVR, 0}; pg8::StaticOrder S; S.init(1024, MP, G, (bx + 128) % G); EpiVup E{vt}; pg8::gemm_phase(lds, g, S, E); }
    }
    SEAM2(8, 10);
    if (IN(10)) {
        const bool sfirst = (bx >> 3) & 1;
        if (sfirst) for (int it = vcu; it < 2 * DB; it += G) sattn_item(P, it >> 1, it & 1, lds, tid, wave, lane);
        for (int u = vcu; u < 256; u += G) {
            const int bh = u >> 4, p = u & 15;
            attn_prompt_unit(qbuf, kfull, vt, obuf, bh >> 3, bh & 7, 31 - p, lds, tid, wave, lane);
            attn_prompt_unit(qbuf, kfull, vt, obuf, bh >> 3, bh & 7, p, lds, tid, wave, lane);
        }
        if (!sfirst) for (int it = vcu; it < 2 * DB; it += G) sattn_item(P, it >> 1, it & 1, lds, tid, wave, lane);
    }
    SEAM2(10, 12);
    if (IN(12)) {
        { SgH<1> E{nullptr, nullptr, nullptr, nullptr, hbA, hbB, ssq + 3 * SSQ_V}; const SgALoadComb AL{(const float*)(ws + WS_PART), (const float*)(ws + WS_ML)};
          for (int u = vcu; u < 256; u += G) sg_gemm_l<4, 1>(lds, AL, 0, wo, D, u, E, tid, wave, lane); }
        pg8::Gemm g{obuf, wo, MP, D, D, D, 0}; pg8::StaticOrder S; S.init(MP, D, G, bx);
        EpiH<1> E{nullptr, nullptr, nullptr, nullptr, nullptr, hbA, hbB, ssq + 3 * SSQ_V}; pg8::gemm_phase(lds, g, S, E); }
    SEAM(12);
    if (IN(13)) {
        { SgUp E{ssq + 3 * SSQ_V, abuf}; for (int u = vcu; u < 256; u += G) sg_gemm<4, 4>(lds, hbB + (size_t)MP * D, D, 0, wup + (size_t)FF * D, D, u, E, tid, wave, lane); }
        pg8::Gemm g{hbB, wup + (size_t)FF * D, MP, FF, D, D, 0}; pg8::StaticOrder S; S.init(MP, FF, G, bx); EpiUp E{ssq + 3 * SSQ_V, abuf}; pg8::gemm_phase(lds, g, S, E); }
    SEAM(13);
    if (IN(14)) {
        { SgH<1> E{nullptr, nullptr, nullptr, nullptr, hbB, hbA, ssq + 4 * SSQ_V}; for (int u = vcu; u < 256; u += G) sg_gemm<4, 1>(lds, abuf + (size_t)MP * FF, FF, 0, wdown + (size_t)FF * D, FF, u, E, tid, wave, lane); }
        pg8::Gemm g{abuf, wdown + (size_t)FF * D, MP, D, FF, FF, 0}; pg8::StaticOrder S; S.init(MP, D, G, bx);
        EpiH<1> E{nullptr, nullptr, nullptr, nullptr, nullptr, hbB, hbA, ssq + 4 * SSQ_V}; pg8::gemm_phase(lds, g, S, E); }
    SEAM(14);
    if (IN(15)) {
        { SgH<2> E{nullptr, nullptr, ssq + 4 * SSQ_V, proj + (size_t)M * D, hbA, hbB, ssq + 5 * SSQ_V}; for (int u = vcu; u < 256; u += G) sg_gemm<4, 1>(lds, hbA + (size_t)MP * D, D, 0, wgate + (size_t)D * D, D, u, E, tid, wave, lane); }
        pg8::Gemm g{hbA, wgate + (size_t)D * D, MP, D, D, D, 0}; pg8::StaticOrder S; S.init(MP, D, G, bx);
        EpiH<2> E{nullptr, nullptr, nullptr, ssq + 4 * SSQ_V, proj + (size_t)M * D, hbA, hbB, ssq + 5 * SSQ_V}; pg8::gemm_phase(lds, g, S, E); }
    SEAM(15);
    if (IN(16)) {
        f32x4 gn[4];
#pragma unroll
        for (int j = 0; j < 4; ++j) gn[j] = ((const f32x4*)P.in[I_NFIN])[lane + 64 * j];
        for (int row0 = 4 * gw; row0 < M; row0 += 4 * NGW) {
            u32x2 hv[4][4]; float sp[4];
#pragma unroll
            for (int e = 0; e < 4; ++e) { sp[e] = (lane < 16) ? ssq[5 * SSQ_V + (size_t)(row0 + e) * 16 + lane] : 0.f;
#pragma unroll
                for (int j = 0; j < 4; ++j) hv[e][j] = ((const u32x2*)(hbB + (size_t)(row0 + e) * D))[lane + 64 * j]; }
#pragma unroll
            for (int e = 0; e < 4; ++e) { const float rstd = 1.0f / sqrtf(wave_sum(sp[e]) * (1.0f / D) + EPS);
#pragma unroll
                for (int j = 0; j < 4; ++j) ((f32x4*)(out + O_Y + (size_t)(row0 + e) * D))[lane + 64 * j] = unpk4(hv[e][j]) * rstd * gn[j]; }
        }
    }
#undef IN
#undef SEAM
#undef SEAM2
#undef wpool
#undef wup
#undef wdown
#undef wgate
#undef wproj
#undef wdkvq
#undef wuq
#undef wukt
#undef wuvt
#undef wukb
#undef wo
#undef cs
#undef rstd0
#undef dbuf
#undef pb
#undef hbA
#undef hbB
#undef ssq
#undef abuf
#undef proj
#undef raw
#undef cb
#undef krbs
#undef cqb
#undef rstdq
#undef qbuf
#undef qs
#undef kfull
#undef vt
#undef obuf
}

extern "C" void kernel_launch(void* const* d_in, const int* in_sizes, int n_in, void* d_out, int out_size, void* d_ws, size_t ws_size, hipStream_t stream) {
    static int grid = 0;
    if (grid == 0) {
        if (n_in != 27 || (size_t)out_size != O_END || ws_size < WS_END) { fprintf(stderr, "kernel_launch: shape mismatch (n_in %d, out %d, ws %zu; need 27, %zu, %zu)\n", n_in, out_size, ws_size, (size_t)O_END, (size_t)WS_END); grid = -1; return; }
        int dev = 0, cus = 0, per_cu = 0;
        if (hipGetDevice(&dev) != hipSuccess || hipDeviceGetAttribute(&cus, hipDeviceAttributeMultiprocessorCount, dev) != hipSuccess) { grid = -1; return; }
        if (hipFuncSetAttribute((const void*)yoco_fwd, hipFuncAttributeMaxDynamicSharedMemorySize, LDS_BYTES) != hipSuccess) { fprintf(stderr, "kernel_launch: hipFuncSetAttribute failed\n"); grid = -1; return; }
        if (hipOccupancyMaxActiveBlocksPerMultiprocessor(&per_cu, (const void*)yoco_fwd, 512, LDS_BYTES) != hipSuccess || per_cu < 1) fprintf(stderr, "kernel_launch: occupancy query reports %d\n", per_cu);
        (void)hipGetLastError();
        grid = cus;
    }
    if (grid < 0) return;
    (void)hipMemsetAsync((char*)d_ws + WS_CTL, 0, CTL_BYTES, stream);
    Params p{};
    for (int i = 0; i < 27; ++i) p.in[i] = (const float*)d_in[i];
    p.out = (float*)d_out; p.ws = (unsigned char*)d_ws;
#if MK_N_LAUNCHES == 1
    p.ph_lo = 0; p.ph_hi = NPH;
    hipLaunchKernelGGL(yoco_fwd, dim3(grid), dim3(512), LDS_BYTES, stream, p);
#else
    for (int k = 0; k < NPH; ++k) { p.ph_lo = k; p.ph_hi = k + 1; hipLaunchKernelGGL(yoco_fwd, dim3(grid), dim3(512), LDS_BYTES, stream, p); }
#endif
    const hipError_t le = hipPeekAtLastError();
    if (le != hipSuccess) fprintf(stderr, "kernel_launch: launch failed: %s\n", hipGetErrorName(le));
}
```

Baseline: 1.653 ms.

## Fuse latent/rope/q-norm post-processing into the DKVQ GEMM epilogue

Phase 7, a separate pass over the fp32 raw DKVQ output, is removed. Its work now runs in a new DKVQ GEMM epilogue that writes the latent, applies rope to k and writes the q-latent, emitting partial sum-of-squares per row. The RMSNorm rescale is deferred to the downstream Q, K-up and V-up epilogues, and kv_norm is folded into the transposed W_uk/W_uv weights, so one grid-wide barrier and a round trip through global memory go away. In exchange it adds a separate unscaled W_uv copy for the sample path, a leftover pass that writes the normalised latent outputs, and extra rstd loads in several epilogues.

New measurement: 1.645 ms. Within noise of the previous version (-0.5%).

```diff
diff --git a/kernel.hip b/kernel.hip
--- a/kernel.hip
+++ b/kernel.hip
@@ -48,7 +48,8 @@
 constexpr size_t WS_WUQ   = WS_WDKVQ + al256((size_t)NDKVQ * D * 2);
 constexpr size_t WS_WUKT  = WS_WUQ   + al256((size_t)NH * QH * QR * 2);
 constexpr size_t WS_WUVT  = WS_WUKT  + al256((size_t)1024 * 256 * 2);
-constexpr size_t WS_WUKB  = WS_WUVT  + al256((size_t)1024 * 256 * 2);
+constexpr size_t WS_WUVP  = WS_WUVT  + al256((size_t)1024 * 256 * 2);
+constexpr size_t WS_WUKB  = WS_WUVP  + al256((size_t)1024 * 256 * 2);
 constexpr size_t WS_WO    = WS_WUKB  + al256((size_t)1024 * 256 * 2);
 constexpr size_t WS_CS    = WS_WO    + al256((size_t)D * D * 2);
 constexpr size_t WS_RSTD0 = WS_CS    + al256((size_t)NPOS * 64 * 4);
@@ -280,6 +281,18 @@
             rs[ai][m] = 1.0f / sqrtf(t * (1.0f / 1024.0f) + EPS);
         }
 }
+template <int NS> __device__ __forceinline__ void load_rstd_p(const float* ssqp, float inv_n, const pg8::Unit& u, int wr, int fr, int fq, float (&rs)[2][4]) {
+#pragma unroll
+    for (int ai = 0; ai < 2; ++ai)
+#pragma unroll
+        for (int m = 0; m < 4; ++m) {
+            const int row = u.pm * 256 + ai * 128 + wr * 64 + m * 16 + fr;
+            float t;
+            if (NS == 4) t = ssqp[(size_t)row * 4 + fq]; else { const f32x2 a = ((const f32x2*)(ssqp + (size_t)row * 8))[fq]; t = a.x + a.y; }
+            t += __shfl_xor(t, 16); t += __shfl_xor(t, 32);
+            rs[ai][m] = 1.0f / sqrtf(t * inv_n + EPS);
+        }
+}
 template <int MODE> struct EpiH {
     static constexpr bool PERM = true;
     const float* xp; const float* xs; const float* scale; const float* ssq_in; const bf16_t* proj;
@@ -380,18 +393,20 @@
             }
     }
 };
+__host__ __device__ __forceinline__ int kperm(int c) { if (c < KVR) return c; const int r = c - KVR, i = r & 31, sec = r >> 5; return KVR + 32 * (i >> 4) + 16 * sec + (i & 15); }
 __host__ __device__ __forceinline__ int qperm(int c) { const int e = c % QH; if (e < NOPE) return c; const int r = e - NOPE, i = r & 31, sec = r >> 5; return c - e + NOPE + 32 * (i >> 4) + 16 * sec + (i & 15); }
 struct EpiQ {
     static constexpr bool PERM = false;
-    const float* rstdq; const float* cs; bf16_t* qbuf; bf16_t* qs;
+    const float* ssqq_; const float* cs; bf16_t* qbuf; bf16_t* qs;
     __device__ __forceinline__ void operator()(const f32x4 (&acc)[2][2][4][2], const pg8::Unit& u, int wr, int wc, int fr_in, int fq_in) const {
         int fr = fr_in, fq = fq_in; asm volatile("" : "+v"(fr), "+v"(fq));
         const bool smp = u.pm >= MP / 256;
+        float rq[2][4]; load_rstd_p<8>(ssqq_, 1.0f / QR, u, wr, fr, fq, rq);
 #pragma unroll
         for (int ai = 0; ai < 2; ++ai)
 #pragma unroll
             for (int m = 0; m < 4; ++m) {
-                const int row = u.pm * 256 + ai * 128 + wr * 64 + m * 16 + fr; const float r = rstdq[row]; const int pos = smp ? PAST + ((row - MP) & 7) : (row & (SEQ - 1));
+                const int row = u.pm * 256 + ai * 128 + wr * 64 + m * 16 + fr; const float r = rq[ai][m]; const int pos = smp ? PAST + ((row - MP) & 7) : (row & (SEQ - 1));
                 bf16_t* qrow = qbuf + (size_t)row * (NH * QH);
 #pragma unroll
                 for (int bj = 0; bj < 2; ++bj) {
@@ -414,19 +429,72 @@
             }
     }
 };
+struct EpiDkvq {
+    static constexpr bool PERM = false;
+    const float* ssq_in; const float* cs; float* craw_; bf16_t* cb_; bf16_t* cqb_; float* ssqc_; float* ssqq_; float* out; bf16_t* kfull_; bf16_t* krbs_;
+    __device__ __forceinline__ void operator()(const f32x4 (&acc)[2][2][4][2], const pg8::Unit& u, int wr, int wc, int fr_in, int fq_in) const {
+        int fr = fr_in, fq = fq_in; asm volatile("" : "+v"(fr), "+v"(fq));
+        float rs[2][4]; load_rstd(ssq_in, u, wr, fr, fq, rs);
+        const bool smp = u.pm >= MP / 256;
+#pragma unroll
+        for (int ai = 0; ai < 2; ++ai)
+#pragma unroll
+            for (int m = 0; m < 4; ++m) {
+                const int row = u.pm * 256 + ai * 128 + wr * 64 + m * 16 + fr; const float r = rs[ai][m];
+                float sq = 0.f;
+                if (u.pn == 0) {
+#pragma unroll
+                    for (int bj = 0; bj < 2; ++bj)
+#pragma unroll
+                        for (int n = 0; n < 2; ++n) { const int col = bj * 128 + wc * 32 + n * 16 + 4 * fq; const f32x4 v = acc[ai][bj][m][n] * r;
+                            *(f32x4*)(craw_ + (size_t)row * KVR + col) = v; u32x2 w; w.x = pk2(v.x, v.y); w.y = pk2(v.z, v.w); *(u32x2*)(cb_ + (size_t)row * KVR + col) = w;
+                            sq += (v.x * v.x + v.y * v.y) + (v.z * v.z + v.w * v.w); }
+                    sq += __shfl_xor(sq, 16); sq += __shfl_xor(sq, 32);
+                    if (fq == 0) ssqc_[(size_t)row * 4 + wc] = sq;
+                } else {
+#pragma unroll
+                    for (int bj = 0; bj < 2; ++bj) {
+                        const int g0 = (u.pn - 1) * 256 + bj * 128 + wc * 32;
+                        if (g0 < ROPE) {
+                            const int i0 = 16 * (g0 >> 5) + 4 * fq, pos = smp ? PAST + ((row - MP) & 7) : (row & (SEQ - 1));
+                            const f32x4 x1 = acc[ai][bj][m][0] * r, x2 = acc[ai][bj][m][1] * r;
+                            const f32x4 cn = *(const f32x4*)(cs + (size_t)pos * 64 + i0), sn = *(const f32x4*)(cs + (size_t)pos * 64 + 32 + i0);
+                            const f32x4 o1 = x1 * cn - x2 * sn, o2 = x2 * cn + x1 * sn;
+                            float* ko = smp ? out + O_KS + (size_t)(row - MP) * ROPE : out + O_KP + (size_t)row * ROPE;
+                            *(f32x4*)(ko + i0) = o1; *(f32x4*)(ko + 32 + i0) = o2;
+                            u32x2 w1, w2; w1.x = pk2(o1.x, o1.y); w1.y = pk2(o1.z, o1.w); w2.x = pk2(o2.x, o2.y); w2.y = pk2(o2.z, o2.w);
+                            if (smp) { bf16_t* kd = krbs_ + (size_t)(row - MP) * ROPE; *(u32x2*)(kd + i0) = w1; *(u32x2*)(kd + 32 + i0) = w2; }
+                            else { const int b = row >> 13, t = row & (SEQ - 1);
+#pragma unroll
+                                for (int h = 0; h < NH; ++h) { bf16_t* kd = kfull_ + ((size_t)(b * NH + h) * SEQ + t) * QH + NOPE; *(u32x2*)(kd + i0) = w1; *(u32x2*)(kd + 32 + i0) = w2; } }
+                        } else if (g0 < ROPE + QR) {
+#pragma unroll
+                            for (int n = 0; n < 2; ++n) { const int qi = g0 - ROPE + n * 16 + 4 * fq; const f32x4 v = acc[ai][bj][m][n] * r;
+                                u32x2 w; w.x = pk2(v.x, v.y); w.y = pk2(v.z, v.w); *(u32x2*)(cqb_ + (size_t)row * QR + qi) = w;
+                                sq += (v.x * v.x + v.y * v.y) + (v.z * v.z + v.w * v.w); }
+                        }
+                    }
+                    sq += __shfl_xor(sq, 16); sq += __shfl_xor(sq, 32);
+                    if (fq == 0) ssqq_[(size_t)row * 8 + (u.pn - 1) * 4 + wc] = sq;
+                }
+                asm volatile("" ::: "memory");
+            }
+    }
+};
 struct EpiKup {
     static constexpr bool PERM = true;
-    bf16_t* kfull;
+    bf16_t* kfull; const float* ssqc_;
     __device__ __forceinline__ void operator()(const f32x4 (&acc)[2][2][4][2], const pg8::Unit& u, int wr, int wc, int fr_in, int fq_in) const {
         int fr = fr_in, fq = fq_in; asm volatile("" : "+v"(fr), "+v"(fq));
         const int col0 = u.pn * 256 + wc * 32 + 8 * fq;
+        float rc[2][4]; load_rstd_p<4>(ssqc_, 1.0f / KVR, u, wr, fr, fq, rc);
 #pragma unroll
         for (int ai = 0; ai < 2; ++ai)
 #pragma unroll
             for (int m = 0; m < 4; ++m) {
-                const int row = u.pm * 256 + ai * 128 + wr * 64 + m * 16 + fr; const int b = row >> 13, t = row & (SEQ - 1);
-#pragma unroll
-                for (int bj = 0; bj < 2; ++bj) { const int col = col0 + bj * 128; const int h = col >> 7, nn = col & 127; const f32x4 a = acc[ai][bj][m][0], c = acc[ai][bj][m][1];
+                const int row = u.pm * 256 + ai * 128 + wr * 64 + m * 16 + fr; const int b = row >> 13, t = row & (SEQ - 1); const float r = rc[ai][m];
+#pragma unroll
+                for (int bj = 0; bj < 2; ++bj) { const int col = col0 + bj * 128; const int h = col >> 7, nn = col & 127; const f32x4 a = acc[ai][bj][m][0] * r, c = acc[ai][bj][m][1] * r;
                     u32x4 w; w.x = pk2(a.x, a.y); w.y = pk2(a.z, a.w); w.z = pk2(c.x, c.y); w.w = pk2(c.z, c.w);
                     *(u32x4*)(kfull + ((size_t)(b * NH + h) * SEQ + t) * QH + nn) = w; }
                 asm volatile("" ::: "memory");
@@ -435,17 +503,22 @@
 };
 struct EpiVup {
     static constexpr bool PERM = true;
-    bf16_t* vt;
+    bf16_t* vt; const float* ssqc_;
     __device__ __forceinline__ void operator()(const f32x4 (&acc)[2][2][4][2], const pg8::Unit& u, int wr, int wc, int fr_in, int fq_in) const {
         int fr = fr_in, fq = fq_in; asm volatile("" : "+v"(fr), "+v"(fq));
         const int col0 = u.pn * 256 + wc * 32 + 8 * fq;
+        f32x4 rt[2][2];
+#pragma unroll
+        for (int bj = 0; bj < 2; ++bj)
+#pragma unroll
+            for (int k = 0; k < 8; ++k) { const f32x4 p4 = *(const f32x4*)(ssqc_ + (size_t)(col0 + bj * 128 + k) * 4); rt[bj][k >> 2][k & 3] = 1.0f / sqrtf(((p4.x + p4.y) + (p4.z + p4.w)) * (1.0f / KVR) + EPS); }
 #pragma unroll
         for (int ai = 0; ai < 2; ++ai)
 #pragma unroll
             for (int m = 0; m < 4; ++m) {
                 const int row = u.pm * 256 + ai * 128 + wr * 64 + m * 16 + fr; const int h = row >> 7, v = row & 127;
 #pragma unroll
-                for (int bj = 0; bj < 2; ++bj) { const int col = col0 + bj * 128; const int b = col >> 13, t = col & (SEQ - 1); const f32x4 a = acc[ai][bj][m][0], c = acc[ai][bj][m][1];
+                for (int bj = 0; bj < 2; ++bj) { const int col = col0 + bj * 128; const int b = col >> 13, t = col & (SEQ - 1); const f32x4 a = acc[ai][bj][m][0] * rt[bj][0], c = acc[ai][bj][m][1] * rt[bj][1];
                     u32x4 w; w.x = pk2(a.x, a.y); w.y = pk2(a.z, a.w); w.z = pk2(c.x, c.y); w.w = pk2(c.z, c.w);
                     *(u32x4*)(vt + ((size_t)(b * NH + h) * VD + v) * SEQ + t) = w; }
                 asm volatile("" ::: "memory");
@@ -579,7 +652,7 @@
     }
 };
 
-template <bool QPERM = false>
+template <int PMODE = 0>
 __device__ __forceinline__ void transpose_item(const float* W, const float* kscale, int K, int N, bf16_t* WT, int row_off, LAS float* scr, int item, int lane) {
     const int nblk = N / 32, kb = item / nblk, nb = item % nblk, k0 = 64 * kb, n0 = 32 * nb;
     { f32x4 v[8];
@@ -593,7 +666,7 @@
 #pragma unroll
     for (int j = 0; j < 4; ++j) { const int n = (lane >> 3) + 8 * j; const LAS float* s = scr + (8 * c) * 33 + n;
         u32x4 o; o.x = pk2(s[0 * 33], s[1 * 33]); o.y = pk2(s[2 * 33], s[3 * 33]); o.z = pk2(s[4 * 33], s[5 * 33]); o.w = pk2(s[6 * 33], s[7 * 33]);
-        *(u32x4*)(WT + (size_t)(row_off + (QPERM ? qperm(n0 + n) : n0 + n)) * K + k0 + 8 * c) = o; }
+        *(u32x4*)(WT + (size_t)(row_off + (PMODE == 1 ? qperm(n0 + n) : (PMODE == 2 ? kperm(n0 + n) : n0 + n))) * K + k0 + 8 * c) = o; }
     LDS_WAIT(); asm volatile("" ::: "memory");
 }
 
@@ -896,7 +969,7 @@
     { bf16x8 ao[16];
 #pragma unroll
       for (int ks = 0; ks < 16; ++ks) { u32x4 z = {0u, 0u, 0u, 0u}; if (r32 < DS) z = *(const LAS u32x4*)(lds + SA_OI + (r32 * 8 + wave) * SA_QI_PITCH + (16 * ks + 8 * g) * 2); ao[ks] = __builtin_bit_cast(bf16x8, z); }
-      const bf16_t* wv = (const bf16_t*)(ws + WS_WUVT) + (size_t)(wave * VD + r32) * KVR + 8 * g;
+      const bf16_t* wv = (const bf16_t*)(ws + WS_WUVP) + (size_t)(wave * VD + r32) * KVR + 8 * g;
 #pragma unroll 2
       for (int nt = 0; nt < 4; ++nt) {
           f32x16 acc;
@@ -969,11 +1042,12 @@
 #define ssq ((float*)(ws + WS_SSQ))
 #define abuf ((bf16_t*)(ws + WS_ABUF))
 #define proj ((bf16_t*)(ws + WS_PROJ))
-#define raw ((float*)(ws + WS_RAW))
+#define craw ((float*)(ws + WS_RAW))
+#define ssqc ((float*)(ws + WS_RAW + (size_t)M * KVR * 4))
+#define ssqq ((float*)(ws + WS_RAW + (size_t)M * KVR * 4 + (size_t)M * 16))
 #define cb ((bf16_t*)(ws + WS_CB))
 #define krbs ((bf16_t*)(ws + WS_KRBS))
 #define cqb ((bf16_t*)(ws + WS_CQB))
-#define rstdq ((float*)(ws + WS_RSTDQ))
 #define qbuf ((bf16_t*)(ws + WS_QBUF))
 #define qs ((bf16_t*)(ws + WS_QS))
 #define kfull ((bf16_t*)(ws + WS_KFULL))
@@ -991,9 +1065,10 @@
         TI(P.in[I_WDOWN], nullptr, FF, D, wdown, 0) TI(P.in[I_WDOWN] + (size_t)D * FF, nullptr, FF, D, wdown + (size_t)FF * D, 0)
         TI(P.in[I_WGATE], P.in[I_NPLE], D, D, wgate, 0) TI(P.in[I_WGATE] + (size_t)D * D, P.in[I_NPLE] + D, D, D, wgate + (size_t)D * D, 0)
         TI(P.in[I_WPROJ], nullptr, PLE, D, wproj, 0) TI(P.in[I_WPROJ] + (size_t)PLE * D, nullptr, PLE, D, wproj + (size_t)PLE * D, 0)
-        TI(P.in[I_WDKV], P.in[I_NKV], D, 320, wdkvq, 0) TI(P.in[I_WDQ], P.in[I_NMIX] + D, D, QR, wdkvq, 320)
-        { const int n_items = (QR / 64) * (NH * QH / 32); for (; it < n_items; it += NGW) transpose_item<true>(P.in[I_WUQ], P.in[I_QN], QR, NH * QH, wuq, 0, scr, it, lane); it -= n_items; }
-        TI(P.in[I_WUK], nullptr, KVR, 1024, wukt, 0) TI(P.in[I_WUV], nullptr, KVR, 1024, wuvt, 0)
+        { const int n_items = (D / 64) * (320 / 32); for (; it < n_items; it += NGW) transpose_item<2>(P.in[I_WDKV], P.in[I_NKV], D, 320, wdkvq, 0, scr, it, lane); it -= n_items; }
+        TI(P.in[I_WDQ], P.in[I_NMIX] + D, D, QR, wdkvq, 320)
+        { const int n_items = (QR / 64) * (NH * QH / 32); for (; it < n_items; it += NGW) transpose_item<1>(P.in[I_WUQ], P.in[I_QN], QR, NH * QH, wuq, 0, scr, it, lane); it -= n_items; }
+        TI(P.in[I_WUK], P.in[I_KVN], KVR, 1024, wukt, 0) TI(P.in[I_WUV], P.in[I_KVN], KVR, 1024, wuvt, 0) TI(P.in[I_WUV], nullptr, KVR, 1024, (bf16_t*)(ws + WS_WUVP), 0)
         TI(P.in[I_WO], nullptr, D, D, wo, 0)
 #undef TI
         for (int i = gtid; i < 64 * D / 8; i += NGT) *(u32x4*)(wdkvq + (size_t)704 * D + (size_t)i * 8) = (u32x4){0u, 0u, 0u, 0u};
@@ -1094,48 +1169,24 @@
         EpiH<2> E{nullptr, nullptr, nullptr, ssq + 1 * SSQ_V, proj, hbB, hbA, ssq + 2 * SSQ_V}; pg8::gemm_phase(lds, g, S, E); }
     SEAM(5);
     if (IN(6)) {
-        pg8::Gemm g{hbA, wdkvq, M, NDKVQ, D, D, 0}; pg8::StaticOrder S; S.init(M, NDKVQ, G, bx); EpiF32<1> E{raw, NDKVQ, ssq + 2 * SSQ_V}; pg8::gemm_phase(lds, g, S, E); }
-    SEAM(6);
-    if (IN(7)) {
-        const f32x4 kvn = ((const f32x4*)P.in[I_KVN])[lane];
-        for (int row0 = 2 * gw; row0 < M; row0 += 2 * NGW) {
-            f32x4 c4[2], k1[2], k2[2], cn_[2], sn_[2]; f32x2 q2[2][3];
-            const int l8 = lane & 7, hh = lane >> 3;
-#pragma unroll
-            for (int e = 0; e < 2; ++e) { const int row = row0 + e; const float* rr = raw + (size_t)row * NDKVQ;
-                const int pos = row < MP ? (row & (SEQ - 1)) : PAST + ((row - MP) & 7);
-                c4[e] = ((const f32x4*)rr)[lane];
-                k1[e] = *(const f32x4*)(rr + 256 + 4 * l8); k2[e] = *(const f32x4*)(rr + 288 + 4 * l8);
-                cn_[e] = *(const f32x4*)(cs + (size_t)pos * 64 + 4 * l8); sn_[e] = *(const f32x4*)(cs + (size_t)pos * 64 + 32 + 4 * l8);
-#pragma unroll
-                for (int k = 0; k < 3; ++k) q2[e][k] = *(const f32x2*)(rr + 320 + 2 * lane + 128 * k); }
-#pragma unroll
-            for (int e = 0; e < 2; ++e) { const int row = row0 + e; const bool isp = row < MP;
-                const float sc = wave_sum((c4[e].x * c4[e].x + c4[e].y * c4[e].y) + (c4[e].z * c4[e].z + c4[e].w * c4[e].w));
-                const float rc = 1.0f / sqrtf(sc * (1.0f / KVR) + EPS);
-                const f32x4 cn = c4[e] * rc * kvn;
-                float* lo_ = isp ? out + O_LP + (size_t)row * KVR : out + O_LS + (size_t)(row - MP) * KVR;
-                ((f32x4*)lo_)[lane] = cn;
-                { u32x2 o; o.x = pk2(cn.x, cn.y); o.y = pk2(cn.z, cn.w); ((u32x2*)(cb + (size_t)row * KVR))[lane] = o; }
-                const f32x4 o1 = k1[e] * cn_[e] - k2[e] * sn_[e], o2 = k2[e] * cn_[e] + k1[e] * sn_[e];
-                u32x2 w1, w2; w1.x = pk2(o1.x, o1.y); w1.y = pk2(o1.z, o1.w); w2.x = pk2(o2.x, o2.y); w2.y = pk2(o2.z, o2.w);
-                if (hh == 0) { float* ko = isp ? out + O_KP + (size_t)row * ROPE : out + O_KS + (size_t)(row - MP) * ROPE; *(f32x4*)(ko + 4 * l8) = o1; *(f32x4*)(ko + 32 + 4 * l8) = o2;
-                    if (!isp) { bf16_t* kd = krbs + (size_t)(row - MP) * ROPE; *(u32x2*)(kd + 4 * l8) = w1; *(u32x2*)(kd + 32 + 4 * l8) = w2; } }
-                if (isp) { const int b = row >> 13, t = row & (SEQ - 1); bf16_t* kd = kfull + ((size_t)(b * NH + hh) * SEQ + t) * QH + NOPE; *(u32x2*)(kd + 4 * l8) = w1; *(u32x2*)(kd + 32 + 4 * l8) = w2; }
-                float s = 0.f;
-#pragma unroll
-                for (int k = 0; k < 3; ++k) s += q2[e][k].x * q2[e][k].x + q2[e][k].y * q2[e][k].y;
-                s = wave_sum(s);
-                if (lane == 0) rstdq[row] = 1.0f / sqrtf(s * (1.0f / QR) + EPS);
-#pragma unroll
-                for (int k = 0; k < 3; ++k) *(unsigned*)(cqb + (size_t)row * QR + 2 * lane + 128 * k) = pk2(q2[e][k].x, q2[e][k].y); }
-        }
-    }
-    SEAM(7);
+        pg8::Gemm g{hbA, wdkvq, M, NDKVQ, D, D, 0}; pg8::StaticOrder S; S.init(M, NDKVQ, G, bx); EpiDkvq E{ssq + 2 * SSQ_V, cs, craw, cb, cqb, ssqc, ssqq, out, kfull, krbs}; pg8::gemm_phase(lds, g, S, E); }
+    SEAM2(6, 8);
     if (IN(8)) {
-        if (SUBM & 1) { pg8::Gemm g{cqb, wuq, M, NH * QH, QR, QR, 0}; pg8::StaticOrder S; S.init(M, NH * QH, G, bx); EpiQ E{rstdq, cs, qbuf, qs}; pg8::gemm_phase(lds, g, S, E); }
-        if (SUBM & 2) { pg8::Gemm g{cb, wukt, MP, 1024, KVR, KVR, 0}; pg8::StaticOrder S; S.init(MP, 1024, G, (bx + 128) % G); EpiKup E{kfull}; pg8::gemm_phase(lds, g, S, E); }
-        if (SUBM & 4) { pg8::Gemm g{wuvt, cb, 1024, MP, KVR, KVR, 0}; pg8::StaticOrder S; S.init(1024, MP, G, (bx + 128) % G); EpiVup E{vt}; pg8::gemm_phase(lds, g, S, E); }
+        if (SUBM & 1) { pg8::Gemm g{cqb, wuq, M, NH * QH, QR, QR, 0}; pg8::StaticOrder S; S.init(M, NH * QH, G, bx); EpiQ E{ssqq, cs, qbuf, qs}; pg8::gemm_phase(lds, g, S, E); }
+        if (SUBM & 2) { pg8::Gemm g{cb, wukt, MP, 1024, KVR, KVR, 0}; pg8::StaticOrder S; S.init(MP, 1024, G, (bx + 128) % G); EpiKup E{kfull, ssqc}; pg8::gemm_phase(lds, g, S, E); }
+        if (SUBM & 4) { pg8::Gemm g{wuvt, cb, 1024, MP, KVR, KVR, 0}; pg8::StaticOrder S; S.init(1024, MP, G, (bx + 128) % G); EpiVup E{vt, ssqc}; pg8::gemm_phase(lds, g, S, E); }
+        { const f32x4 kvn = ((const f32x4*)P.in[I_KVN])[lane];
+          for (int row0 = 2 * gw; row0 < M; row0 += 2 * NGW) {
+              f32x4 c4[2], p4[2];
+#pragma unroll
+              for (int e = 0; e < 2; ++e) { c4[e] = ((const f32x4*)(craw + (size_t)(row0 + e) * KVR))[lane]; p4[e] = *(const f32x4*)(ssqc + (size_t)(row0 + e) * 4); }
+#pragma unroll
+              for (int e = 0; e < 2; ++e) { const int row = row0 + e; const bool isp = row < MP;
+                  const float rc = 1.0f / sqrtf(((p4[e].x + p4[e].y) + (p4[e].z + p4[e].w)) * (1.0f / KVR) + EPS);
+                  const f32x4 cn = c4[e] * rc * kvn;
+                  float* lo_ = isp ? out + O_LP + (size_t)row * KVR : out + O_LS + (size_t)(row - MP) * KVR;
+                  ((f32x4*)lo_)[lane] = cn;
+                  if (!isp) { u32x2 o; o.x = pk2(cn.x, cn.y); o.y = pk2(cn.z, cn.w); ((u32x2*)(cb + (size_t)row * KVR))[lane] = o; } } } }
     }
     SEAM2(8, 10);
     if (IN(10)) {
@@ -1208,11 +1259,12 @@
 #undef ssq
 #undef abuf
 #undef proj
-#undef raw
+#undef craw
+#undef ssqc
+#undef ssqq
 #undef cb
 #undef krbs
 #undef cqb
-#undef rstdq
 #undef qbuf
 #undef qs
 #undef kfull
```
